# Kernel optimization log

Hardware: AMD Instinct MI355X
Metric: run time of the kernel (lower is better)

## Reference

```python
"""One layer of a hybrid diffusion / flow-matching backbone over latent tokens.

Two parallel token-mixer branches read the same adaLN-modulated, RMS-normalised input:
  A) FNet-style Fourier mixing: real part of the 2-D DFT over (positions, group channels), 4 channel groups.
  B) 2-D neighbourhood attention (NATTEN style) over the latent grid: a clamped min(8, ROWS) x 16 window of
     latent keys plus ALL context keys in one softmax; learned per-head 2-D relative position bias, QK-norm,
     2-D axial rotary on latent queries / keys.
Each branch carries a SiLU gate path (Mamba-block widening), is projected to D_MODEL, and the branches are merged
by per-channel sigmoid gates computed from the input (Griffin-style), followed by one output projection.
Context tokens form an un-noised prefix of the same trunk (same weights, modulated by c_ctx) and only read context.

Inputs:  x (BATCH, SEQ, D_MODEL), c (BATCH, D_MODEL), ctx (BATCH, CTX_LEN, D_MODEL), c_ctx (D_MODEL,), per-layer weights.
Output:  latent stream (BATCH, SEQ, D_MODEL).
"""
import jax, jax.numpy as jnp
from jax import lax

D_MODEL = 2048
BATCH = 8
SEQ = 2048
DEPTH = 1

GRID_W = 64
CTX_LEN = 256
N_HEADS = 16
HEAD_DIM = D_MODEL // N_HEADS
ATTN_WIDTH = N_HEADS * HEAD_DIM
F_GROUPS = 4
F_GROUP_DIM = D_MODEL // 8
F_WIDTH = F_GROUPS * F_GROUP_DIM
MAX_WIN_R = 8
WIN_C = 16
ROT_PER_AXIS = HEAD_DIM // 2
ROPE_BASE = 10000.0
EPS = 1e-6

OFF_ZF = F_WIDTH
OFF_Q = 2 * F_WIDTH
OFF_K = OFF_Q + ATTN_WIDTH
OFF_V = OFF_K + ATTN_WIDTH
OFF_ZA = OFF_V + ATTN_WIDTH
OFF_GF = OFF_ZA + ATTN_WIDTH
OFF_GA = OFF_GF + D_MODEL
IN_WIDTH = OFF_GA + D_MODEL
SPLIT_POINTS = (OFF_ZF, OFF_Q, OFF_K, OFF_V, OFF_ZA, OFF_GF, OFF_GA)


def _rms(x):
    xf = x.astype(jnp.float32)
    return (xf * lax.rsqrt(jnp.mean(xf * xf, axis=-1, keepdims=True) + EPS)).astype(x.dtype)


def _qk_norm(x, gain):
    return _rms(x) * gain.astype(x.dtype)


def _heads(t):
    B, N, _ = t.shape
    return t.reshape(B, N, N_HEADS, HEAD_DIM).transpose(0, 2, 1, 3)


def _merge_heads(t):
    B, H, N, Dh = t.shape
    return t.transpose(0, 2, 1, 3).reshape(B, N, H * Dh)


def _axial_rope(n_tok):
    t = jnp.arange(n_tok)
    pos = jnp.stack([t // GRID_W, t % GRID_W], axis=-1).astype(jnp.float32)
    n_freq = ROT_PER_AXIS // 2
    inv_freq = ROPE_BASE ** (-jnp.arange(n_freq, dtype=jnp.float32) / n_freq)
    ang = pos[..., None] * inv_freq
    return jnp.cos(ang), jnp.sin(ang)


def _apply_rope(x, cos, sin):
    B, H, N, Dh = x.shape
    xr = x.reshape(B, H, N, 2, 2, ROT_PER_AXIS // 2)
    x0, x1 = xr[..., 0, :], xr[..., 1, :]
    cos = cos.astype(x.dtype)
    sin = sin.astype(x.dtype)
    out = jnp.stack([x0 * cos - x1 * sin, x1 * cos + x0 * sin], axis=-2)
    return out.reshape(B, H, N, Dh)


def _fourier_mix(u):
    B, N, _ = u.shape
    ug = u.reshape(B, N, F_GROUPS, F_GROUP_DIM).astype(jnp.float32)
    y = jnp.fft.fft2(ug, axes=(1, 3), norm="ortho").real
    return y.reshape(B, N, F_WIDTH).astype(u.dtype)


def _merge_branches(u_f, z_f, o, z_a, g_f, g_a, w_f_out, w_a_out, w_out):
    y_f = (_fourier_mix(u_f) * jax.nn.silu(z_f)) @ w_f_out
    y_a = (o * jax.nn.silu(z_a)) @ w_a_out
    y = jax.nn.sigmoid(g_f) * y_f + jax.nn.sigmoid(g_a) * y_a
    return y @ w_out


def _neighbourhood_attention(q, k, v, k_ctx, v_ctx, rpb):
    B, H, S, Dh = q.shape
    rows = S // GRID_W
    win_r = min(MAX_WIN_R, rows)
    scale = HEAD_DIM ** -0.5
    qg = q.reshape(B, H, rows, GRID_W, Dh)
    kg = k.reshape(B, H, rows, GRID_W, Dh)
    vg = v.reshape(B, H, rows, GRID_W, Dh)
    cols = jnp.arange(GRID_W)
    col_start = jnp.clip(cols - WIN_C // 2, 0, GRID_W - WIN_C)
    col_idx = col_start[:, None] + jnp.arange(WIN_C)[None, :]
    dc_idx = col_idx - cols[:, None] + (WIN_C - 1)

    def one_row(r):
        r_start = jnp.clip(r - win_r // 2, 0, rows - win_r)
        q_r = lax.dynamic_index_in_dim(qg, r, axis=2, keepdims=False)
        k_band = lax.dynamic_slice_in_dim(kg, r_start, win_r, axis=2)
        v_band = lax.dynamic_slice_in_dim(vg, r_start, win_r, axis=2)
        k_nb = k_band[:, :, :, col_idx, :]
        v_nb = v_band[:, :, :, col_idx, :]
        dr_idx = r_start + jnp.arange(win_r) - r + (MAX_WIN_R - 1)
        bias = rpb[:, dr_idx[:, None, None], dc_idx[None, :, :]]
        bias = bias.transpose(0, 2, 1, 3).reshape(H, GRID_W, win_r * WIN_C).astype(jnp.float32)
        s_loc = jnp.einsum('bhqd,bhiqjd->bhqij', q_r, k_nb).reshape(B, H, GRID_W, win_r * WIN_C)
        s_ctx = jnp.einsum('bhqd,bhld->bhql', q_r, k_ctx)
        logits = jnp.concatenate([s_loc.astype(jnp.float32) * scale + bias,
                                  s_ctx.astype(jnp.float32) * scale], axis=-1)
        p = jax.nn.softmax(logits, axis=-1).astype(v.dtype)
        n_loc = win_r * WIN_C
        p_loc = p[..., :n_loc].reshape(B, H, GRID_W, win_r, WIN_C)
        p_ctx = p[..., n_loc:]
        return (jnp.einsum('bhqij,bhiqjd->bhqd', p_loc, v_nb)
                + jnp.einsum('bhql,bhld->bhqd', p_ctx, v_ctx))

    out = lax.map(one_row, jnp.arange(rows))
    return out.transpose(1, 2, 0, 3, 4).reshape(B, H, S, Dh)


def _latent_mixer(h, k_ctx, v_ctx, w_in, q_gain, k_gain, rpb, w_f_out, w_a_out, w_out):
    S = h.shape[1]
    u_f, z_f, q, k, v, z_a, g_f, g_a = jnp.split(h @ w_in, SPLIT_POINTS, axis=-1)
    cos, sin = _axial_rope(S)
    q = _apply_rope(_qk_norm(_heads(q), q_gain), cos, sin)
    k = _apply_rope(_qk_norm(_heads(k), k_gain), cos, sin)
    o = _merge_heads(_neighbourhood_attention(q, k, _heads(v), k_ctx, v_ctx, rpb))
    return _merge_branches(u_f, z_f, o, z_a, g_f, g_a, w_f_out, w_a_out, w_out)


def _context_kv(h_ctx, w_in, k_gain):
    k, v = jnp.split(h_ctx @ w_in[:, OFF_K:OFF_ZA], [ATTN_WIDTH], axis=-1)
    return _qk_norm(_heads(k), k_gain), _heads(v)


def _context_mixer(h_ctx, w_in, q_gain, k_gain, w_f_out, w_a_out, w_out):
    u_f, z_f, q, k, v, z_a, g_f, g_a = jnp.split(h_ctx @ w_in, SPLIT_POINTS, axis=-1)
    q = _qk_norm(_heads(q), q_gain)
    k = _qk_norm(_heads(k), k_gain)
    v = _heads(v)
    logits = jnp.einsum('bhqd,bhkd->bhqk', q, k).astype(jnp.float32) * (HEAD_DIM ** -0.5)
    p = jax.nn.softmax(logits, axis=-1).astype(v.dtype)
    o = _merge_heads(jnp.einsum('bhqk,bhkd->bhqd', p, v))
    return _merge_branches(u_f, z_f, o, z_a, g_f, g_a, w_f_out, w_a_out, w_out), k, v


def setup_inputs(seed: int = 0) -> dict:
    key = jax.random.key(seed)
    ks = jax.random.split(key, 14)
    f32 = jnp.float32
    nrm = lambda k, shape, s: jax.random.normal(k, shape, f32) * s
    return {
        "x": nrm(ks[0], (BATCH, SEQ, D_MODEL), 1.0),
        "c": nrm(ks[1], (BATCH, D_MODEL), 1.0),
        "ctx": nrm(ks[2], (BATCH, CTX_LEN, D_MODEL), 1.0),
        "c_ctx": nrm(ks[3], (D_MODEL,), 1.0),
        "w_mod": nrm(ks[4], (DEPTH, D_MODEL, 3 * D_MODEL), D_MODEL ** -0.5),
        "b_mod": nrm(ks[5], (DEPTH, 3 * D_MODEL), 0.02),
        "w_in": nrm(ks[6], (DEPTH, D_MODEL, IN_WIDTH), D_MODEL ** -0.5),
        "q_gain": 1.0 + nrm(ks[7], (DEPTH, HEAD_DIM), 0.02),
        "k_gain": 1.0 + nrm(ks[8], (DEPTH, HEAD_DIM), 0.02),
        "rpb": nrm(ks[9], (DEPTH, N_HEADS, 2 * MAX_WIN_R - 1, 2 * WIN_C - 1), 0.1),
        "w_f_out": nrm(ks[10], (DEPTH, F_WIDTH, D_MODEL), F_WIDTH ** -0.5),
        "w_a_out": nrm(ks[11], (DEPTH, ATTN_WIDTH, D_MODEL), ATTN_WIDTH ** -0.5),
        "w_out": nrm(ks[12], (DEPTH, D_MODEL, D_MODEL), D_MODEL ** -0.5),
    }


def reference(x, c, ctx, c_ctx, w_mod, b_mod, w_in, q_gain, k_gain, rpb, w_f_out, w_a_out, w_out):
    silu_c = jax.nn.silu(c)
    silu_cc = jax.nn.silu(c_ctx)
    for l in range(DEPTH):
        mod_x = silu_c @ w_mod[l] + b_mod[l]
        mod_c = silu_cc @ w_mod[l] + b_mod[l]
        shift_x, scale_x, gate_x = jnp.split(mod_x[:, None, :], 3, axis=-1)
        shift_c, scale_c, gate_c = jnp.split(mod_c, 3, axis=-1)
        h_ctx = _rms(ctx) * (1.0 + scale_c) + shift_c
        h_x = _rms(x) * (1.0 + scale_x) + shift_x
        if l < DEPTH - 1:
            y_ctx, k_ctx, v_ctx = _context_mixer(h_ctx, w_in[l], q_gain[l], k_gain[l],
                                                 w_f_out[l], w_a_out[l], w_out[l])
            ctx_next = ctx + gate_c * y_ctx
        else:
            k_ctx, v_ctx = _context_kv(h_ctx, w_in[l], k_gain[l])
            ctx_next = ctx
        y_x = _latent_mixer(h_x, k_ctx, v_ctx, w_in[l], q_gain[l], k_gain[l], rpb[l],
                            w_f_out[l], w_a_out[l], w_out[l])
        x = x + gate_x * y_x
        ctx = ctx_next
    return x
```

## Files before the change

### kernel.hip

```cpp
#include <hip/hip_runtime.h>
#include <stdint.h>
#include <string.h>
#include <stdio.h>

typedef unsigned short bf16_t;
typedef short bf16x8 __attribute__((ext_vector_type(8)));
typedef float f32x4 __attribute__((ext_vector_type(4)));
typedef unsigned u32x4 __attribute__((ext_vector_type(4)));
typedef unsigned u32x2 __attribute__((ext_vector_type(2)));

constexpr int D = 2048, NB = 8, S = 2048, L = 256, NH = 16, HD = 128, FW = 1024, INW = 14336;
constexpr int OFF_ZF = 1024, OFF_Q = 2048, OFF_K = 4096, OFF_V = 6144, OFF_ZA = 8192, OFF_GF = 10240, OFF_GA = 12288;
constexpr size_t MiB = 1u << 20;
constexpr float QSCALE = 0.08838834764831845f * 1.4426950408889634f;
constexpr size_t WS_UZ = 0, WS_Q = 64 * MiB, WS_K = 128 * MiB, WS_V = 192 * MiB, WS_SZA = 256 * MiB, WS_SGF = 320 * MiB, WS_SGA = 384 * MiB,
                 WS_KC = 448 * MiB, WS_VC = 456 * MiB, WS_WFA = 464 * MiB, WS_WO = 476 * MiB, WS_DFTA = 484 * MiB,
                 WS_CTL = 500 * MiB, WS_MOD = 501 * MiB, WS_ROPE = 502 * MiB, WS_CS = 503 * MiB, WS_MODP = 504 * MiB, WS_END = 512 * MiB;
constexpr size_t DO_H = 0, DO_HC = 64 * MiB, DO_WIN = 72 * MiB, DO_PQT = 0;

__device__ __forceinline__ unsigned f2bf(float f) { unsigned u = __float_as_uint(f); return (u + 0x7fffu + ((u >> 16) & 1u)) >> 16; }
__device__ __forceinline__ float bf2f(unsigned h) { return __uint_as_float(h << 16); }
__device__ __forceinline__ float silu_f(float z) { return z / (1.0f + expf(-z)); }
__device__ __forceinline__ float sigm_f(float z) { return 1.0f / (1.0f + expf(-z)); }
__device__ __forceinline__ float wave_sum(float v) {
#pragma unroll
    for (int o = 1; o < 64; o <<= 1) v += __shfl_xor(v, o);
    return v;
}
__device__ __forceinline__ float wave_max(float v) {
#pragma unroll
    for (int o = 1; o < 64; o <<= 1) v = fmaxf(v, __shfl_xor(v, o));
    return v;
}

#define LAS __attribute__((address_space(3)))
#define GAS __attribute__((address_space(1)))
typedef GAS unsigned gu32;
#define RLX_AGENT __ATOMIC_RELAXED, __HIP_MEMORY_SCOPE_AGENT
#define LDS_WAIT() asm volatile("s_waitcnt lgkmcnt(0)" ::: "memory")
#define VM_WAIT() asm volatile("s_waitcnt vmcnt(0)" ::: "memory")
constexpr int NWAVES = 8;
constexpr int RING_BYTES = 131072, LDSCTL_OFF = RING_BYTES, MISC_OFF = LDSCTL_OFF + 320, XCH_OFF = LDSCTL_OFF + 1024, LDS_BYTES = 147456;
constexpr int CW_BAR = 4096;

#define XB_TMO      128
#define XB_XCNT(j)  (256  + 64 * (j))
#define XB_XSUB(j)  (1280 + 64 * (j))
#define XB_XGEN(j)  (2304 + 64 * (j))
#define XB_TOP      3328
#define XB_TOPGEN   3392
#define XCD_BAR_WORDS 3456
#define XB_SPIN_CAP (1u << 18)
__device__ __forceinline__ unsigned xb_ld(unsigned* p)              { return __hip_atomic_load(p, __ATOMIC_RELAXED, __HIP_MEMORY_SCOPE_AGENT); }
__device__ __forceinline__ unsigned xb_add(unsigned* p, unsigned v) { return __hip_atomic_fetch_add(p, v, __ATOMIC_RELAXED, __HIP_MEMORY_SCOPE_AGENT); }
__device__ __forceinline__ unsigned xb_xcc_id() { return (unsigned)__builtin_amdgcn_s_getreg((3 << 11) | 20) & 0xFu; }
#define XB_SPIN(cond, bar) do { unsigned _sp = 0; while (cond) { __builtin_amdgcn_s_sleep(1); \
    if ((++_sp & 255u) == 0u) { if (xb_ld(&(bar)[XB_TMO])) break; if (_sp > XB_SPIN_CAP) { atomicAdd(&(bar)[XB_TMO], 1u); break; } } } } while (0)
struct XcdBarrier { unsigned* bar; unsigned x; volatile LAS unsigned* st; };
__device__ __forceinline__ XcdBarrier xcd_barrier_post(unsigned* bar, volatile LAS unsigned* st) {
    XcdBarrier b; b.bar = bar; b.x = xb_xcc_id(); b.st = st;
    if (threadIdx.x == 0) (void)xb_add(&bar[XB_XCNT(b.x)], 1u);
    return b;
}
__device__ __forceinline__ void xcd_barrier_complete(unsigned* bar, unsigned x, unsigned& nloc, unsigned& nx) {
    const unsigned G = gridDim.x * gridDim.y * gridDim.z;
    unsigned sum, cnt, mine, sp = 0u;
    for (;;) {
        sum = 0u; cnt = 0u; mine = 0u;
#pragma unroll
        for (unsigned j = 0; j < 16; ++j) { const unsigned c = xb_ld(&bar[XB_XCNT(j)]); sum += c; cnt += (c > 0u) ? 1u : 0u; mine = (j == x) ? c : mine; }
        if (sum == G) break;
        __builtin_amdgcn_s_sleep(1);
        if ((++sp & 255u) == 0u) { if (xb_ld(&bar[XB_TMO])) break; if (sp > XB_SPIN_CAP) { atomicAdd(&bar[XB_TMO], 1u); break; } }
    }
    nloc = mine > 0u ? mine : 1u; nx = cnt > 0u ? cnt : 1u;
}
__device__ __forceinline__ void xcd_barrier(const XcdBarrier& b) {
    asm volatile("s_waitcnt vmcnt(0)" ::: "memory");
    __syncthreads();
    if (threadIdx.x == 0) {
        unsigned* bar = b.bar;
        __builtin_amdgcn_s_waitcnt(0);
        unsigned nloc = b.st[0], nx = b.st[1];
        if (nloc == 0u) { xcd_barrier_complete(bar, b.x, nloc, nx); b.st[0] = nloc; b.st[1] = nx; }
        const unsigned old = xb_add(&bar[XB_XSUB(b.x)], 1u);
        const unsigned gen = old / nloc;
        if (old + 1u == (gen + 1u) * nloc) {
            __builtin_amdgcn_fence(__ATOMIC_RELEASE, "agent");
            asm volatile("s_waitcnt vmcnt(0)" ::: "memory");
            const unsigned og = xb_add(&bar[XB_TOP], 1u);
            const unsigned tg = og / nx;
            if (og + 1u == (tg + 1u) * nx) xb_add(&bar[XB_TOPGEN], 1u);
            else XB_SPIN(xb_ld(&bar[XB_TOPGEN]) == tg, bar);
            __builtin_amdgcn_fence(__ATOMIC_ACQUIRE, "agent");
            xb_add(&bar[XB_XGEN(b.x)], 1u);
            asm volatile("s_waitcnt vmcnt(0)" ::: "memory");
        } else {
            XB_SPIN(xb_ld(&bar[XB_XGEN(b.x)]) == gen, bar);
            __builtin_amdgcn_fence(__ATOMIC_ACQUIRE, "agent");
            asm volatile("s_waitcnt vmcnt(0)" ::: "memory");
        }
    }
    __syncthreads();
}

namespace pg8 {
constexpr int BM = 256, BK = 64, HALF = 128, HTB = HALF * BK * 2, STAGE_BYTES = 8 * HTB;
__host__ __device__ __forceinline__ int lds_byte(int r, int c) { const int st = (r >> 4) * 2 + (c >> 5), rr = r & 15, cc = c & 31, ob = rr * 64 + cc * 2; return st * 1024 + (ob ^ (((ob >> 9) & 1) << 5)); }
__host__ __device__ __forceinline__ void stage_rc(int b, int& R, int& C) { const int st = b / 1024, sb = b % 1024, swz = sb ^ (((sb >> 9) & 1) << 5); R = (st >> 1) * 16 + swz / 64; C = (st & 1) * 32 + (swz % 64) / 2; }
__host__ __device__ __forceinline__ int perm32(int rho) { const int n = rho >> 4, i = rho & 15; return 8 * (i >> 2) + 4 * n + (i & 3); }
struct Unit { int pm, pn, x0, x1, nt, keep; long aoff, boff; };
struct Gemm { const bf16_t* A; const bf16_t* Bt; int lda, ldb; };
__device__ __forceinline__ unsigned cvt_pk_bf16(float lo, float hi) { unsigned r; asm volatile("v_cvt_pk_bf16_f32 %0, %1, %2" : "=v"(r) : "v"(lo), "v"(hi)); return r; }

template <class Epi, class Sched>
__device__ __forceinline__ void gemm_phase(LAS unsigned char* lds, const Gemm g, const Sched& S, const Epi& E) {
    int tid = threadIdx.x; asm volatile("" : "+v"(tid));
    const int wid = __builtin_amdgcn_readfirstlane(tid >> 6), lane = tid & 63, wr = wid >> 2, wc = wid & 3, fr = lane & 15, fq = lane >> 4;
    unsigned voffA[2], voffB[2];
#pragma unroll
    for (int i = 0; i < 2; ++i) { int R, C; stage_rc(tid * 16 + i * 8192, R, C); const int Rb = 64 * (R >> 5) + perm32(R & 31);
        voffA[i] = (unsigned)(R * g.lda + C) * 2u; voffB[i] = (unsigned)(Rb * g.ldb + C) * 2u; }
    const size_t kstep = (size_t)(BK * 2);
    const size_t hstepA = (size_t)HALF * g.lda * 2, hstepB = (size_t)32 * g.ldb * 2;
    const unsigned ldsw = (unsigned)wid * 1024u;
    const int aoff = lds_byte(wr * 64 + fr, fq * 8), boff = lds_byte(wc * 32 + fr, fq * 8);
#define PG8_SA(b, h) (((b) * 2 + (h)) * HTB)
#define PG8_SB(b, h) ((4 + (b) * 2 + (h)) * HTB)
#define PG8_STAGE(bufoff, gbase, voff) do { _Pragma("unroll") for (int _i = 0; _i < 2; ++_i) \
        __builtin_amdgcn_global_load_lds((const unsigned*)((const char*)(gbase) + (voff)[_i]), (LAS unsigned*)(lds + (bufoff) + ldsw + _i * 8192), 16, 0, 0); } while (0)
#define PG8_LDA(dst, b, h) do { _Pragma("unroll") for (int m = 0; m < 4; ++m) _Pragma("unroll") for (int k = 0; k < 2; ++k) dst[m][k] = *(const LAS bf16x8*)(lds + PG8_SA(b, h) + aoff + m * 2048 + k * 1024); } while (0)
#define PG8_LDB(dst, b, h) do { _Pragma("unroll") for (int n = 0; n < 2; ++n) _Pragma("unroll") for (int k = 0; k < 2; ++k) dst[n][k] = *(const LAS bf16x8*)(lds + PG8_SB(b, h) + boff + n * 2048 + k * 1024); } while (0)
#define PG8_MMA(ai, bj, At, Bt) do { __builtin_amdgcn_s_setprio(1); _Pragma("unroll") for (int m = 0; m < 4; ++m) _Pragma("unroll") for (int n = 0; n < 2; ++n) _Pragma("unroll") for (int k = 0; k < 2; ++k) \
        acc[ai][bj][m][n] = __builtin_amdgcn_mfma_f32_16x16x32_bf16(Bt[n][k], At[m][k], acc[ai][bj][m][n], 0, 0, 0); __builtin_amdgcn_s_setprio(0); } while (0)
#define PG8_WAIT_V(n) asm volatile("s_waitcnt vmcnt(" #n ")" ::: "memory")
#define PG8_WAIT_L(n) asm volatile("s_waitcnt lgkmcnt(" #n ")" ::: "memory")
#define PG8_BAR __builtin_amdgcn_s_barrier()
#define PG8_SCHED __builtin_amdgcn_sched_barrier(0)
    Unit cur, nxt; int ui = 0;
    if (!S.next(0, cur)) return;
    f32x4 acc[2][2][4][2];
#pragma unroll
    for (int a = 0; a < 2; ++a)
#pragma unroll
        for (int b = 0; b < 2; ++b)
#pragma unroll
            for (int m = 0; m < 4; ++m)
#pragma unroll
                for (int n = 0; n < 2; ++n) acc[a][b][m][n] = (f32x4){0.f, 0.f, 0.f, 0.f};
    bf16x8 At[4][2], B0[2][2], B1[2][2];
    const char* cA = (const char*)g.A + cur.aoff; const char* cB = (const char*)g.Bt + cur.boff;
    PG8_STAGE(PG8_SB(0, 0), cB, voffB); PG8_STAGE(PG8_SB(0, 1), cB + hstepB, voffB); PG8_STAGE(PG8_SA(0, 0), cA, voffA); PG8_STAGE(PG8_SA(0, 1), cA + hstepA, voffA);
    if (wr == 1) PG8_BAR;
    PG8_WAIT_V(2); PG8_BAR;
    PG8_STAGE(PG8_SB(1, 0), cB + kstep, voffB); PG8_STAGE(PG8_SA(1, 0), cA + kstep, voffA); PG8_STAGE(PG8_SB(1, 1), cB + hstepB + kstep, voffB);
    PG8_WAIT_V(6); PG8_BAR;
    for (;;) {
        const bool has_next = S.next(ui + 1, nxt);
        const char* nA = has_next ? (const char*)g.A + nxt.aoff : cA; const char* nB = has_next ? (const char*)g.Bt + nxt.boff : cB;
        int nt = cur.nt; asm volatile("" : "+s"(nt));
        for (int t = 0; t < nt; t += 2) {
            const bool last = (t == nt - 2);
            const char* a1 = cA + (size_t)(t + 1) * kstep;
            const char* a2 = last ? nA : cA + (size_t)(t + 2) * kstep; const char* b2 = last ? nB : cB + (size_t)(t + 2) * kstep;
            const char* a3 = a2 + kstep; const char* b3 = b2 + kstep;
            PG8_LDB(B0, 0, 0); PG8_LDB(B1, 0, 1); PG8_SCHED; PG8_LDA(At, 0, 0); PG8_STAGE(PG8_SA(1, 1), a1 + hstepA, voffA);
            PG8_WAIT_V(8); PG8_WAIT_L(0); PG8_BAR; PG8_MMA(0, 0, At, B0); PG8_MMA(0, 1, At, B1); PG8_BAR; PG8_SCHED;
            PG8_LDA(At, 0, 1); PG8_STAGE(PG8_SB(0, 0), b2, voffB); PG8_STAGE(PG8_SB(0, 1), b2 + hstepB, voffB); PG8_STAGE(PG8_SA(0, 0), a2, voffA);
            PG8_WAIT_V(8); PG8_WAIT_L(0); PG8_BAR; PG8_MMA(1, 0, At, B0); PG8_MMA(1, 1, At, B1); PG8_BAR; PG8_SCHED;
            PG8_LDB(B0, 1, 0); PG8_LDB(B1, 1, 1); PG8_SCHED; PG8_LDA(At, 1, 0); PG8_STAGE(PG8_SA(0, 1), a2 + hstepA, voffA);
            PG8_WAIT_V(8); PG8_WAIT_L(0); PG8_BAR; PG8_MMA(0, 0, At, B0); PG8_MMA(0, 1, At, B1); PG8_BAR; PG8_SCHED;
            PG8_LDA(At, 1, 1); PG8_STAGE(PG8_SB(1, 0), b3, voffB); PG8_STAGE(PG8_SB(1, 1), b3 + hstepB, voffB); PG8_STAGE(PG8_SA(1, 0), a3, voffA);
            PG8_WAIT_V(8); PG8_WAIT_L(0); PG8_BAR; PG8_MMA(1, 0, At, B0); PG8_MMA(1, 1, At, B1); PG8_BAR; PG8_SCHED;
        }
        if (wr == 0) PG8_BAR;
        E(acc, cur, wr, wc, fr, fq, lds, wid, lane);
        if (!has_next) break;
        if (!cur.keep) {
#pragma unroll
        for (int a = 0; a < 2; ++a)
#pragma unroll
            for (int b = 0; b < 2; ++b)
#pragma unroll
                for (int m = 0; m < 4; ++m)
#pragma unroll
                    for (int n = 0; n < 2; ++n) acc[a][b][m][n] = (f32x4){0.f, 0.f, 0.f, 0.f};
        }
        cur = nxt; cA = nA; cB = nB; ++ui;
        if (wr == 1) PG8_BAR;
    }
    PG8_WAIT_V(0);
    PG8_BAR;
#undef PG8_SA
#undef PG8_SB
#undef PG8_STAGE
#undef PG8_LDA
#undef PG8_LDB
#undef PG8_MMA
#undef PG8_WAIT_V
#undef PG8_WAIT_L
#undef PG8_BAR
#undef PG8_SCHED
}
}

__device__ __forceinline__ float fast_sigm(float z) { return __builtin_amdgcn_rcpf(1.0f + __builtin_amdgcn_exp2f(-1.4426950408889634f * z)); }
__device__ __forceinline__ float fast_silu(float z) { return z * fast_sigm(z); }

struct SchedInproj {
    int G, c;
    __device__ __forceinline__ bool next(int i, pg8::Unit& u) const {
        const long L = (long)i * G + c; if (L >= 3712) return false;
        if (L < 3584) { const int xcd = (int)(L & 7), off = (int)(L >> 3); u.pm = 8 * xcd + (off & 7); u.pn = off >> 3; }
        else { const int q = (int)L - 3584; u.pm = 64 + (q & 7); u.pn = 16 + (q >> 3); }
        u.x0 = 0; u.x1 = 0; u.nt = D / 64; u.keep = 0; u.aoff = (long)u.pm * 256 * D * 2; u.boff = (long)u.pn * 256 * D * 2; return true;
    }
};
struct EpiInproj {
    unsigned char* ws; const float* qg; const float* kg; const float2* rope;
    __device__ __forceinline__ void operator()(f32x4 (&acc)[2][2][4][2], const pg8::Unit& u, int wr, int wc, int fr, int fq, LAS unsigned char* lds, int wid, int lane) const {
        const bool isctx = u.pm >= 64;
        const int blk = u.pn >> 3;
        const int act = (blk == 0) ? ((u.pn >= 4) ? 1 : 0) : (blk == 1 || blk == 2) ? 3 : (blk == 3) ? 0 : (blk == 4) ? 1 : 2;
        bf16_t* dst; int row0;
        if (!isctx) { dst = (bf16_t*)(ws + (size_t)blk * 64 * MiB); row0 = u.pm * 256; }
        else { dst = (bf16_t*)(ws + (blk == 2 ? WS_KC : WS_VC)); row0 = (u.pm - 64) * 256; }
        const int colb = (u.pn & 7) * 256 + wc * 64 + 8 * fq;
        if (act != 3) {
#pragma unroll
            for (int ai = 0; ai < 2; ++ai)
#pragma unroll
                for (int m = 0; m < 4; ++m) {
                    bf16_t* rowp = dst + (size_t)(row0 + ai * 128 + wr * 64 + m * 16 + fr) * D + colb;
#pragma unroll
                    for (int bj = 0; bj < 2; ++bj) {
                        f32x4 v0 = acc[ai][bj][m][0], v1 = acc[ai][bj][m][1];
                        if (act == 1) { v0[0] = fast_silu(v0[0]); v0[1] = fast_silu(v0[1]); v0[2] = fast_silu(v0[2]); v0[3] = fast_silu(v0[3]); v1[0] = fast_silu(v1[0]); v1[1] = fast_silu(v1[1]); v1[2] = fast_silu(v1[2]); v1[3] = fast_silu(v1[3]); }
                        else if (act == 2) { v0[0] = fast_sigm(v0[0]); v0[1] = fast_sigm(v0[1]); v0[2] = fast_sigm(v0[2]); v0[3] = fast_sigm(v0[3]); v1[0] = fast_sigm(v1[0]); v1[1] = fast_sigm(v1[1]); v1[2] = fast_sigm(v1[2]); v1[3] = fast_sigm(v1[3]); }
                        u32x4 w; w[0] = pg8::cvt_pk_bf16(v0[0], v0[1]); w[1] = pg8::cvt_pk_bf16(v0[2], v0[3]); w[2] = pg8::cvt_pk_bf16(v1[0], v1[1]); w[3] = pg8::cvt_pk_bf16(v1[2], v1[3]);
                        __builtin_nontemporal_store(w, (u32x4*)(rowp + bj * 32));
                    }
                }
            return;
        }
        LAS float* X = (LAS float*)(lds + XCH_OFF);
#pragma unroll
        for (int ai = 0; ai < 2; ++ai)
#pragma unroll
            for (int m = 0; m < 4; ++m) {
                float ss = 0.f;
#pragma unroll
                for (int bj = 0; bj < 2; ++bj)
#pragma unroll
                    for (int n = 0; n < 2; ++n) { const f32x4 v = acc[ai][bj][m][n]; ss += (v[0] * v[0] + v[1] * v[1]) + (v[2] * v[2] + v[3] * v[3]); }
                ss += __shfl_xor(ss, 16); ss += __shfl_xor(ss, 32);
                if (fq == 0) X[wid * 128 + ai * 64 + m * 16 + fr] = ss;
            }
        asm volatile("s_waitcnt lgkmcnt(0)" ::: "memory"); __builtin_amdgcn_s_barrier(); asm volatile("" ::: "memory");
        const int ax = wc & 1;
        const float* gain = (blk == 1 ? qg : kg) + ax * 64 + 8 * fq;
        const f32x4 g00 = *(const f32x4*)(gain), g01 = *(const f32x4*)(gain + 4), g10 = *(const f32x4*)(gain + 32), g11 = *(const f32x4*)(gain + 36);
        const float post = (blk == 1) ? QSCALE : 1.0f;
#pragma unroll
        for (int ai = 0; ai < 2; ++ai)
#pragma unroll
            for (int m = 0; m < 4; ++m) {
                const int ridx = ai * 64 + m * 16 + fr;
                const float tot = X[wid * 128 + ridx] + X[(wid ^ 1) * 128 + ridx];
                const float rs = post / sqrtf(tot * (1.0f / HD) + 1e-6f);
                f32x4 x0a = acc[ai][0][m][0] * g00 * rs, x0b = acc[ai][0][m][1] * g01 * rs, x1a = acc[ai][1][m][0] * g10 * rs, x1b = acc[ai][1][m][1] * g11 * rs;
                if (!isctx) {
                    const int t = (row0 + ai * 128 + wr * 64 + m * 16 + fr) & (S - 1);
                    const int pos = ax ? (t & 63) : (t >> 6);
                    const f32x4* rp = (const f32x4*)(rope + pos * 32 + 8 * fq);
                    const f32x4 c0 = rp[0], c1 = rp[1], c2 = rp[2], c3 = rp[3];
                    f32x4 y0a, y0b, y1a, y1b;
                    y0a[0] = x0a[0] * c0[0] - x1a[0] * c0[1]; y1a[0] = x1a[0] * c0[0] + x0a[0] * c0[1];
                    y0a[1] = x0a[1] * c0[2] - x1a[1] * c0[3]; y1a[1] = x1a[1] * c0[2] + x0a[1] * c0[3];
                    y0a[2] = x0a[2] * c1[0] - x1a[2] * c1[1]; y1a[2] = x1a[2] * c1[0] + x0a[2] * c1[1];
                    y0a[3] = x0a[3] * c1[2] - x1a[3] * c1[3]; y1a[3] = x1a[3] * c1[2] + x0a[3] * c1[3];
                    y0b[0] = x0b[0] * c2[0] - x1b[0] * c2[1]; y1b[0] = x1b[0] * c2[0] + x0b[0] * c2[1];
                    y0b[1] = x0b[1] * c2[2] - x1b[1] * c2[3]; y1b[1] = x1b[1] * c2[2] + x0b[1] * c2[3];
                    y0b[2] = x0b[2] * c3[0] - x1b[2] * c3[1]; y1b[2] = x1b[2] * c3[0] + x0b[2] * c3[1];
                    y0b[3] = x0b[3] * c3[2] - x1b[3] * c3[3]; y1b[3] = x1b[3] * c3[2] + x0b[3] * c3[3];
                    x0a = y0a; x0b = y0b; x1a = y1a; x1b = y1b;
                }
                bf16_t* rowp = dst + (size_t)(row0 + ai * 128 + wr * 64 + m * 16 + fr) * D + colb;
                u32x4 w0, w1;
                w0[0] = pg8::cvt_pk_bf16(x0a[0], x0a[1]); w0[1] = pg8::cvt_pk_bf16(x0a[2], x0a[3]); w0[2] = pg8::cvt_pk_bf16(x0b[0], x0b[1]); w0[3] = pg8::cvt_pk_bf16(x0b[2], x0b[3]);
                w1[0] = pg8::cvt_pk_bf16(x1a[0], x1a[1]); w1[1] = pg8::cvt_pk_bf16(x1a[2], x1a[3]); w1[2] = pg8::cvt_pk_bf16(x1b[0], x1b[1]); w1[3] = pg8::cvt_pk_bf16(x1b[2], x1b[3]);
                __builtin_nontemporal_store(w0, (u32x4*)(rowp)); __builtin_nontemporal_store(w1, (u32x4*)(rowp + 32));
            }
    }
};

struct SchedChan {
    int G, c;
    __device__ __forceinline__ bool next(int i, pg8::Unit& u) const {
        const long L = (long)i * G + c; if (L >= 512) return false;
        const int part = (int)(L & 1), g = (int)((L >> 1) & 3), pnt = (int)(L >> 3);
        u.pm = part; u.pn = pnt; u.x0 = g; u.x1 = 0; u.nt = 4; u.keep = 0; u.aoff = (long)part * 256 * 256 * 2; u.boff = ((long)pnt * 256 * D + g * 256) * 2; return true;
    }
};
struct EpiChan {
    bf16_t* PQt;
    __device__ __forceinline__ void operator()(f32x4 (&acc)[2][2][4][2], const pg8::Unit& u, int wr, int wc, int fr, int fq, LAS unsigned char*, int, int) const {
        const int b = u.pn >> 3, n0 = (u.pn & 7) * 256, part = u.pm, g = u.x0;
        bf16_t* base = PQt + ((size_t)(b * 1024 + g * 256) * 4096 + part * 2048 + n0 + wc * 64 + 8 * fq);
#pragma unroll
        for (int ai = 0; ai < 2; ++ai)
#pragma unroll
            for (int m = 0; m < 4; ++m) {
                bf16_t* rowp = base + (size_t)(ai * 128 + wr * 64 + m * 16 + fr) * 4096;
#pragma unroll
                for (int bj = 0; bj < 2; ++bj) { const f32x4 v0 = acc[ai][bj][m][0], v1 = acc[ai][bj][m][1];
                    u32x4 w; w[0] = pg8::cvt_pk_bf16(v0[0], v0[1]); w[1] = pg8::cvt_pk_bf16(v0[2], v0[3]); w[2] = pg8::cvt_pk_bf16(v1[0], v1[1]); w[3] = pg8::cvt_pk_bf16(v1[2], v1[3]);
                    *(u32x4*)(rowp + bj * 32) = w; }
            }
    }
};
struct SchedPos {
    int G, c;
    __device__ __forceinline__ bool next(int i, pg8::Unit& u) const {
        const long L = (long)i * G + c; if (L >= 256) return false;
        const int b = (int)(L >> 5), pm = (int)((L & 31) >> 2), pn = (int)(L & 3);
        u.pm = pm; u.pn = pn; u.x0 = b; u.x1 = 0; u.nt = 64; u.keep = 0; u.aoff = (long)pm * 256 * 4096 * 2; u.boff = ((long)b * 1024 + pn * 256) * 4096 * 2; return true;
    }
};
__device__ __forceinline__ float bflo(unsigned w) { return __uint_as_float(w << 16); }
__device__ __forceinline__ float bfhi(unsigned w) { return __uint_as_float(w & 0xffff0000u); }
struct EpiPos {
    bf16_t* UZ;
    __device__ __forceinline__ void operator()(f32x4 (&acc)[2][2][4][2], const pg8::Unit& u, int wr, int wc, int fr, int fq, LAS unsigned char*, int, int) const {
        bf16_t* base = UZ + ((size_t)(u.x0 * S + u.pm * 256) * D + OFF_ZF + u.pn * 256 + wc * 64 + 8 * fq);
#pragma unroll
        for (int ai = 0; ai < 2; ++ai)
#pragma unroll
            for (int m = 0; m < 4; ++m) {
                bf16_t* rowp = base + (size_t)(ai * 128 + wr * 64 + m * 16 + fr) * D;
#pragma unroll
                for (int bj = 0; bj < 2; ++bj) { const f32x4 v0 = acc[ai][bj][m][0], v1 = acc[ai][bj][m][1];
                    const u32x4 z = *(const u32x4*)(rowp + bj * 32);
                    u32x4 w; w[0] = pg8::cvt_pk_bf16(v0[0] * bflo(z[0]), v0[1] * bfhi(z[0])); w[1] = pg8::cvt_pk_bf16(v0[2] * bflo(z[1]), v0[3] * bfhi(z[1]));
                    w[2] = pg8::cvt_pk_bf16(v1[0] * bflo(z[2]), v1[1] * bfhi(z[2])); w[3] = pg8::cvt_pk_bf16(v1[2] * bflo(z[3]), v1[3] * bfhi(z[3]));
                    *(u32x4*)(rowp + bj * 32) = w; }
            }
    }
};
struct SchedRows {
    int G, c;
    __device__ __forceinline__ bool next(int i, pg8::Unit& u) const {
        const long L = (long)i * G + c; if (L >= 512) return false;
        const int xcd = (int)(L & 7), off = (int)(L >> 3);
        u.pm = 8 * xcd + (off & 7); u.pn = off >> 3; u.x0 = 0; u.x1 = 0; u.nt = D / 64; u.keep = 0; u.aoff = (long)u.pm * 256 * D * 2; u.boff = (long)u.pn * 256 * D * 2; return true;
    }
};
struct SchedY {
    int G, c; long a2off;
    __device__ __forceinline__ bool next(int i, pg8::Unit& u) const {
        const int seg = i & 1; const long L = (long)(i >> 1) * G + c; if (L >= 512) return false;
        const int xcd = (int)(L & 7), off = (int)(L >> 3);
        u.pm = 8 * xcd + (off & 7); u.pn = off >> 3; u.x0 = seg; u.x1 = 0; u.nt = seg ? 32 : 16; u.keep = seg ? 0 : 1;
        u.aoff = (long)u.pm * 256 * D * 2 + (seg ? a2off : 0); u.boff = (long)u.pn * 256 * 3072 * 2 + (seg ? 1024 * 2 : 0); return true;
    }
};
struct EpiY {
    bf16_t* SGF; const bf16_t* SGA;
    __device__ __forceinline__ void mid(f32x4 (&acc)[2][2][4][2], const pg8::Unit& u, int wr, int wc, int fr, int fq) const {
        const size_t base = (size_t)(u.pm * 256 + wr * 64 + fr) * D + u.pn * 256 + wc * 64 + 8 * fq;
#pragma unroll
        for (int ai = 0; ai < 2; ++ai)
#pragma unroll
            for (int m = 0; m < 4; ++m)
#pragma unroll
                for (int bj = 0; bj < 2; ++bj) {
                    const size_t o = base + (size_t)(ai * 128 + m * 16) * D + bj * 32;
                    const u32x4 gf = *(const u32x4*)(SGF + o), ga = *(const u32x4*)(SGA + o);
                    f32x4& v0 = acc[ai][bj][m][0]; f32x4& v1 = acc[ai][bj][m][1];
                    v0[0] *= bflo(gf[0]) * __builtin_amdgcn_rcpf(bflo(ga[0])); v0[1] *= bfhi(gf[0]) * __builtin_amdgcn_rcpf(bfhi(ga[0]));
                    v0[2] *= bflo(gf[1]) * __builtin_amdgcn_rcpf(bflo(ga[1])); v0[3] *= bfhi(gf[1]) * __builtin_amdgcn_rcpf(bfhi(ga[1]));
                    v1[0] *= bflo(gf[2]) * __builtin_amdgcn_rcpf(bflo(ga[2])); v1[1] *= bfhi(gf[2]) * __builtin_amdgcn_rcpf(bfhi(ga[2]));
                    v1[2] *= bflo(gf[3]) * __builtin_amdgcn_rcpf(bflo(ga[3])); v1[3] *= bfhi(gf[3]) * __builtin_amdgcn_rcpf(bfhi(ga[3]));
                    if (bj == 1) asm volatile("" ::: "memory");
                }
    }
    __device__ __forceinline__ void operator()(f32x4 (&acc)[2][2][4][2], const pg8::Unit& u, int wr, int wc, int fr, int fq, LAS unsigned char*, int, int) const {
        if (u.x0 == 0) { mid(acc, u, wr, wc, fr, fq); return; }
        const size_t base = (size_t)(u.pm * 256 + wr * 64 + fr) * D + u.pn * 256 + wc * 64 + 8 * fq;
#pragma unroll
        for (int ai = 0; ai < 2; ++ai)
#pragma unroll
            for (int m = 0; m < 4; ++m)
#pragma unroll
                for (int bj = 0; bj < 2; ++bj) {
                    const size_t o = base + (size_t)(ai * 128 + m * 16) * D + bj * 32;
                    const u32x4 ga = *(const u32x4*)(SGA + o);
                    const f32x4 v0 = acc[ai][bj][m][0], v1 = acc[ai][bj][m][1];
                    u32x4 w; w[0] = pg8::cvt_pk_bf16(v0[0] * bflo(ga[0]), v0[1] * bfhi(ga[0])); w[1] = pg8::cvt_pk_bf16(v0[2] * bflo(ga[1]), v0[3] * bfhi(ga[1]));
                    w[2] = pg8::cvt_pk_bf16(v1[0] * bflo(ga[2]), v1[1] * bfhi(ga[2])); w[3] = pg8::cvt_pk_bf16(v1[2] * bflo(ga[3]), v1[3] * bfhi(ga[3]));
                    *(u32x4*)(SGF + o) = w;
                }
    }
};
struct EpiOut {
    const float* x; const float* mod; float* out;
    __device__ __forceinline__ void operator()(f32x4 (&acc)[2][2][4][2], const pg8::Unit& u, int wr, int wc, int fr, int fq, LAS unsigned char*, int, int) const {
        const int col = u.pn * 256 + wc * 64 + 8 * fq;
        const float* gate = mod + (size_t)(u.pm >> 3) * 3 * D + 2 * D + col;
        f32x4 gt[2][2];
#pragma unroll
        for (int bj = 0; bj < 2; ++bj) { gt[bj][0] = *(const f32x4*)(gate + bj * 32); gt[bj][1] = *(const f32x4*)(gate + bj * 32 + 4); }
#pragma unroll
        for (int ai = 0; ai < 2; ++ai)
#pragma unroll
            for (int m = 0; m < 4; ++m) {
                const size_t o = (size_t)(u.pm * 256 + ai * 128 + wr * 64 + m * 16 + fr) * D + col;
#pragma unroll
                for (int bj = 0; bj < 2; ++bj)
#pragma unroll
                    for (int n = 0; n < 2; ++n) { const f32x4 xv = __builtin_nontemporal_load((const f32x4*)(x + o + bj * 32 + n * 4)); __builtin_nontemporal_store(xv + gt[bj][n] * acc[ai][bj][m][n], (f32x4*)(out + o + bj * 32 + n * 4)); }
            }
    }
};

namespace natt {
typedef short v4i16_t __attribute__((ext_vector_type(4)));
__device__ __forceinline__ v4i16_t vtr(const LAS unsigned char* p) { return __builtin_amdgcn_ds_read_tr16_b64_v4i16((LAS v4i16_t*)p); }
struct Tensors { const bf16_t* Q; bf16_t* O; const bf16_t* K; const bf16_t* V; const bf16_t* KC; const bf16_t* VC; const bf16_t* SZA; const float* rpb; const float* shift; };

__device__ __forceinline__ void pair(const LAS unsigned char* Kb, const LAS unsigned char* Vb, int keybase, const bf16x8 (&qf)[4], f32x4 (&o)[8], float& lsum,
                                     int fr, int fq, bool local, const int (&dcv)[2][4], const LAS float* Trow, float shift) {
    f32x4 sx = (f32x4){0.f, 0.f, 0.f, 0.f}, sy = (f32x4){0.f, 0.f, 0.f, 0.f};
    const int krow = keybase + fr;
#pragma unroll
    for (int ks = 0; ks < 4; ++ks) {
        const int pos = ((4 * ks + fq) ^ (krow & 15)) * 16;
        const bf16x8 kx = *(const LAS bf16x8*)(Kb + krow * 256 + pos), ky = *(const LAS bf16x8*)(Kb + (krow + 16) * 256 + pos);
        sx = __builtin_amdgcn_mfma_f32_16x16x32_bf16(kx, qf[ks], sx, 0, 0, 0);
        sy = __builtin_amdgcn_mfma_f32_16x16x32_bf16(ky, qf[ks], sy, 0, 0, 0);
    }
    float px[4], py[4];
#pragma unroll
    for (int j = 0; j < 4; ++j) {
        if (local) {
            const int ix = dcv[0][j], iy = dcv[1][j];
            const float bx = Trow[ix < 0 ? 0 : ix], by = Trow[iy < 0 ? 0 : iy];
            px[j] = ix < 0 ? 0.f : __builtin_amdgcn_exp2f(sx[j] + bx - shift);
            py[j] = iy < 0 ? 0.f : __builtin_amdgcn_exp2f(sy[j] + by - shift);
        } else { px[j] = __builtin_amdgcn_exp2f(sx[j] - shift); py[j] = __builtin_amdgcn_exp2f(sy[j] - shift); }
    }
    lsum += ((px[0] + px[1]) + (px[2] + px[3])) + ((py[0] + py[1]) + (py[2] + py[3]));
    u32x4 pw; pw[0] = pg8::cvt_pk_bf16(px[0], px[1]); pw[1] = pg8::cvt_pk_bf16(px[2], px[3]); pw[2] = pg8::cvt_pk_bf16(py[0], py[1]); pw[3] = pg8::cvt_pk_bf16(py[2], py[3]);
    const bf16x8 pb = __builtin_bit_cast(bf16x8, pw);
    const int vrow = keybase + 4 * fq + (fr >> 2), sw = (vrow & 7) << 1;
    const LAS unsigned char* vp = Vb + vrow * 256 + (fr & 1) * 8;
    const int ch = (fr & 3) >> 1;
#pragma unroll
    for (int db = 0; db < 8; ++db) {
        const int pos = ((2 * db + ch) ^ sw) * 16;
        const v4i16_t vx = vtr(vp + pos), vy = vtr(vp + 16 * 256 + pos);
        const bf16x8 vf = (bf16x8){vx[0], vx[1], vx[2], vx[3], vy[0], vy[1], vy[2], vy[3]};
        o[db] = __builtin_amdgcn_mfma_f32_16x16x32_bf16(vf, pb, o[db], 0, 0, 0);
    }
}

__device__ __forceinline__ void attn_phase(LAS unsigned char* lds, const Tensors& T, int vcu) {
    int tid = threadIdx.x; asm volatile("" : "+v"(tid));
    const int lane = tid & 63, wid = __builtin_amdgcn_readfirstlane(tid >> 6), fr = lane & 15, fq = lane >> 4;
    const int bh = vcu >> 1, b = bh >> 4, h = bh & 15;
    LAS float* Tb = (LAS float*)(lds + XCH_OFF);
    for (int i = tid; i < 465; i += NWAVES * 64) Tb[i] = T.rpb[h * 465 + i] * 1.4426950408889634f;
    const float shift = T.shift[0];
    const int s = wid & 3, wq = wid >> 2;
    const int cw = (s == 0) ? 0 : (s == 1) ? 8 : (s == 2) ? 24 : 32;
    const int c = 16 * s + fr, cst = min(max(c - 8, 0), 48);
    int dcv[2][4];
#pragma unroll
    for (int blk = 0; blk < 2; ++blk)
#pragma unroll
        for (int j = 0; j < 4; ++j) { const int kc = cw + 16 * blk + 4 * fq + j; dcv[blk][j] = (kc >= cst && kc < cst + 16) ? (kc - c + 15) : -1; }
    const bool isV = wid >= 4;
    const int drow = 16 * (wid & 3) + (lane >> 4), dp = lane & 15;
    for (int ui = 0; ui < 8; ++ui) {
        const int rp = (vcu & 1) * 8 + ui, r0 = 2 * rp, qrow = r0 + wq;
        const int rs0 = min(max(r0 - 4, 0), 24), rs1 = min(max(r0 - 3, 0), 24), rsq = wq ? rs1 : rs0;
        const int ntile = 4 + (rs1 + 8 - rs0);
        const size_t qtok = (size_t)b * S + qrow * 64 + 16 * s + fr;
        const bf16_t* qp = T.Q + qtok * D + h * HD; bf16_t* op = T.O + qtok * D + h * HD;
        bf16x8 qf[4];
#pragma unroll
        for (int ks = 0; ks < 4; ++ks) qf[ks] = *(const bf16x8*)(qp + 32 * ks + 8 * fq);
        f32x4 o[8];
#pragma unroll
        for (int db = 0; db < 8; ++db) o[db] = (f32x4){0.f, 0.f, 0.f, 0.f};
        float lsum = 0.f;
#define NATT_ISSUE(j) do { const int j_ = (j); const bf16_t* src_; \
            if (j_ < 4) src_ = (isV ? T.VC : T.KC) + ((size_t)b * L + 64 * j_) * D + h * HD; \
            else src_ = (isV ? T.V : T.K) + ((size_t)b * S + (rs0 + j_ - 4) * 64) * D + h * HD; \
            LAS unsigned char* dst_ = lds + (j_ & 1) * 32768 + (isV ? 16384 : 0) + (wid & 3) * 4096; \
            _Pragma("unroll") for (int e_ = 0; e_ < 4; ++e_) { const int row_ = drow + 4 * e_; const int c_ = isV ? (dp ^ ((row_ & 7) << 1)) : (dp ^ (row_ & 15)); \
                __builtin_amdgcn_global_load_lds((const unsigned*)(src_ + (size_t)row_ * D + c_ * 8), (LAS unsigned*)(dst_ + e_ * 1024), 16, 0, 0); } } while (0)
        NATT_ISSUE(0);
        for (int j = 0; j < ntile; ++j) {
            asm volatile("s_waitcnt vmcnt(0) lgkmcnt(0)" ::: "memory"); __builtin_amdgcn_s_barrier(); asm volatile("" ::: "memory");
            if (j + 1 < ntile) NATT_ISSUE(j + 1);
            const LAS unsigned char* Kb = lds + (j & 1) * 32768; const LAS unsigned char* Vb = Kb + 16384;
            if (j < 4) {
                pair(Kb, Vb, 0, qf, o, lsum, fr, fq, false, dcv, Tb, shift);
                pair(Kb, Vb, 32, qf, o, lsum, fr, fq, false, dcv, Tb, shift);
            } else {
                const int kr = rs0 + j - 4;
                if (kr >= rsq && kr < rsq + 8) pair(Kb, Vb, cw, qf, o, lsum, fr, fq, true, dcv, Tb + (kr - qrow + 7) * 31, shift);
            }
        }
#undef NATT_ISSUE
        asm volatile("s_waitcnt lgkmcnt(0)" ::: "memory"); __builtin_amdgcn_s_barrier(); asm volatile("" ::: "memory");
        lsum += __shfl_xor(lsum, 16); lsum += __shfl_xor(lsum, 32);
        const float inv = 1.0f / lsum;
        const bf16_t* zp = T.SZA + qtok * D + h * HD + 4 * fq;
#pragma unroll
        for (int db = 0; db < 8; ++db) {
            const u32x2 z = *(const u32x2*)(zp + 16 * db);
            u32x2 w; w[0] = pg8::cvt_pk_bf16(o[db][0] * inv * bflo(z[0]), o[db][1] * inv * bfhi(z[0])); w[1] = pg8::cvt_pk_bf16(o[db][2] * inv * bflo(z[1]), o[db][3] * inv * bfhi(z[1]));
            *(u32x2*)(op + 16 * db + 4 * fq) = w;
        }
    }
}
}

#ifndef REP_P0
#define REP_P0 1
#endif
#ifndef REP_P1
#define REP_P1 1
#endif
#ifndef REP_P2
#define REP_P2 1
#endif
#ifndef REP_P3C
#define REP_P3C 1
#endif
#ifndef REP_ATT
#define REP_ATT 1
#endif
#ifndef REP_P6
#define REP_P6 1
#endif

struct MArgs { const float* in[13]; float* out; unsigned char* ws; int ph_lo, ph_hi, li, pad; };
struct Frame {
    LAS unsigned char* lds; volatile LAS unsigned* MISC; unsigned* ctl; int tid, lane, wave, vcu, G;
};
__device__ __forceinline__ unsigned pk2(float lo, float hi) { return f2bf(lo) | (f2bf(hi) << 16); }

__device__ __forceinline__ void p0_transpose_item(const float* W, int N, bf16_t* WT, int ldo, int koff, int k0, int n0, int lane) {
    f32x4 v[16];
    const float* src = W + (size_t)k0 * N + n0 + 4 * lane;
#pragma unroll
    for (int kk = 0; kk < 16; ++kk) v[kk] = __builtin_nontemporal_load((const f32x4*)(src + (size_t)kk * N));
#pragma unroll
    for (int j = 0; j < 4; ++j) {
        u32x4 a, b;
        a[0] = pk2(v[0][j], v[1][j]); a[1] = pk2(v[2][j], v[3][j]); a[2] = pk2(v[4][j], v[5][j]); a[3] = pk2(v[6][j], v[7][j]);
        b[0] = pk2(v[8][j], v[9][j]); b[1] = pk2(v[10][j], v[11][j]); b[2] = pk2(v[12][j], v[13][j]); b[3] = pk2(v[14][j], v[15][j]);
        bf16_t* dst = WT + (size_t)(n0 + 4 * lane + j) * ldo + koff + k0;
        *(u32x4*)dst = a; *(u32x4*)(dst + 8) = b;
    }
}
__device__ __forceinline__ void p0_mod_item(const float* c, const float* cctx, const float* wmod, const float* bmod, float* mod, LAS unsigned char* lds, int item, int wave, int lane) {
    LAS float* scr = (LAS float*)(lds + wave * 16384);
    LAS f32x4* red = (LAS f32x4*)(lds + 131072 + 1024);
    const int j0 = item * 16, fq = lane >> 4, fr = lane & 15, k0 = wave * 256;
    const float* wp = wmod + (size_t)(k0 + fq) * (3 * D) + j0 + fr;
    float w[64];
#pragma unroll
    for (int i = 0; i < 64; ++i) w[i] = __builtin_nontemporal_load(wp + (size_t)(4 * i) * (3 * D));
#pragma unroll 4
    for (int i = 0; i < 64; ++i) { const int idx = i * 64 + lane, b = idx >> 8, kk = idx & 255; float v = 0.f; if (b < 9) { const float z = (b < 8) ? c[b * D + k0 + kk] : cctx[k0 + kk]; v = z / (1.0f + __expf(-z)); } scr[idx] = v; }
    LDS_WAIT(); asm volatile("" ::: "memory");
    f32x4 acc0 = (f32x4){0.f, 0.f, 0.f, 0.f}, acc1 = (f32x4){0.f, 0.f, 0.f, 0.f};
#pragma unroll
    for (int i = 0; i < 64; i += 2) {
        acc0 = __builtin_amdgcn_mfma_f32_16x16x4f32(scr[fr * 256 + 4 * i + fq], w[i], acc0, 0, 0, 0);
        acc1 = __builtin_amdgcn_mfma_f32_16x16x4f32(scr[fr * 256 + 4 * i + 4 + fq], w[i + 1], acc1, 0, 0, 0);
    }
    red[wave * 64 + lane] = acc0 + acc1;
    __syncthreads();
    if (wave == 0) {
        f32x4 t = red[lane];
#pragma unroll
        for (int ww = 1; ww < 8; ++ww) t += red[ww * 64 + lane];
#pragma unroll
        for (int r = 0; r < 4; ++r) { const int b = 4 * fq + r; if (b < 9) mod[b * 3 * D + j0 + fr] = t[r] + bmod[j0 + fr]; }
    }
    __syncthreads();
}
__device__ __forceinline__ void p0_table_item(float2* rope, bf16_t* CS, bf16_t* DFTA, const float* qg, const float* kg, const float* rpbp, float* shiftp, int item, int lane) {
    if (item == 0) {
        for (int i = 0; i < 32; ++i) { const int gid = i * 64 + lane, pos = gid >> 5, j = gid & 31;
            const float invf = exp2f(-(float)j * 0.41524101186092029f); const float ang = (float)pos * invf; float sn, cs; sincosf(ang, &sn, &cs);
            rope[gid] = make_float2(cs, sn); }
        float mq = fmaxf(fabsf(qg[lane]), fabsf(qg[lane + 64])), mk = fmaxf(fabsf(kg[lane]), fabsf(kg[lane + 64])), mb = 0.f;
        for (int i = lane; i < NH * 465; i += 64) mb = fmaxf(mb, rpbp[i]);
        mq = wave_max(mq); mk = wave_max(mk); mb = wave_max(mb);
        if (lane == 0) shiftp[0] = (11.313708498984761f * mq * mk + mb) * 1.4426950408889634f;
    } else if (item <= 32) {
        const int base = (item - 1) * 4096;
#pragma unroll
        for (int i = 0; i < 8; ++i) { const int e0 = base + (i * 64 + lane) * 8; unsigned w[4];
#pragma unroll
            for (int q = 0; q < 4; ++q) { float v[2];
#pragma unroll
                for (int z = 0; z < 2; ++z) { const int e = e0 + 2 * q + z, part = e >> 16, cp = (e >> 8) & 255, cc = e & 255, mm = (cp * cc) & 255;
                    const float rev = (float)mm * (1.0f / 256.0f); v[z] = (part == 0 ? __builtin_amdgcn_cosf(rev) : __builtin_amdgcn_sinf(rev)) * 0.0625f; }
                w[q] = pk2(v[0], v[1]); }
            *(u32x4*)(CS + e0) = (u32x4){w[0], w[1], w[2], w[3]}; }
    } else {
        const int k1 = item - 33;
#pragma unroll
        for (int i = 0; i < 8; ++i) { const int kk0 = (i * 64 + lane) * 8; unsigned w[4];
#pragma unroll
            for (int q = 0; q < 4; ++q) { float v[2];
#pragma unroll
                for (int z = 0; z < 2; ++z) { const int kk = kk0 + 2 * q + z, part = kk >> 11, n = kk & 2047, mm = (k1 * n) & 2047;
                    const float rev = (float)mm * (1.0f / 2048.0f); v[z] = (part == 0 ? __builtin_amdgcn_cosf(rev) : -__builtin_amdgcn_sinf(rev)) * 0.022097086912079608f; }
                w[q] = pk2(v[0], v[1]); }
            *(u32x4*)(DFTA + (size_t)k1 * 4096 + kk0) = (u32x4){w[0], w[1], w[2], w[3]}; }
    }
}
__device__ __forceinline__ void p1_hnorm_row(const float* src, const float* shift, const float* scale, bf16_t* dst, int lane) {
    f32x4 v[8]; float ss = 0.f;
#pragma unroll
    for (int j = 0; j < 8; ++j) { v[j] = *(const f32x4*)(src + (j * 64 + lane) * 4); ss += (v[j][0] * v[j][0] + v[j][1] * v[j][1]) + (v[j][2] * v[j][2] + v[j][3] * v[j][3]); }
    ss = wave_sum(ss);
    const float rstd = 1.0f / sqrtf(ss * (1.0f / D) + 1e-6f);
#pragma unroll
    for (int j = 0; j < 8; ++j) {
        const int k = (j * 64 + lane) * 4;
        const f32x4 sc = *(const f32x4*)(scale + k), sh = *(const f32x4*)(shift + k);
        u32x2 o;
        o[0] = pk2(v[j][0] * rstd * (1.f + sc[0]) + sh[0], v[j][1] * rstd * (1.f + sc[1]) + sh[1]);
        o[1] = pk2(v[j][2] * rstd * (1.f + sc[2]) + sh[2], v[j][3] * rstd * (1.f + sc[3]) + sh[3]);
        *(u32x2*)(dst + k) = o;
    }
}

__global__ void __launch_bounds__(NWAVES * 64, 2) mega_fwd(MArgs args) {
    extern __shared__ __attribute__((aligned(16))) unsigned char lds_raw[];
    Frame F;
    F.lds = (LAS unsigned char*)lds_raw;
    F.MISC = (volatile LAS unsigned*)(F.lds + MISC_OFF);
    F.tid = threadIdx.x; F.lane = F.tid & 63; F.wave = __builtin_amdgcn_readfirstlane(F.tid >> 6);
    F.G = gridDim.x; { const int bx = blockIdx.x; F.vcu = (F.G % 8 == 0) ? (bx % 8) * (F.G / 8) + bx / 8 : bx; }
    unsigned char* ws = args.ws; unsigned char* dob = (unsigned char*)args.out;
    F.ctl = (unsigned*)(ws + WS_CTL);
    const float* x = args.in[0]; const float* c = args.in[1]; const float* ctx = args.in[2]; const float* cctx = args.in[3];
    const float* wmod = args.in[4]; const float* bmod = args.in[5]; const float* win = args.in[6];
    const float* qg = args.in[7]; const float* kg = args.in[8]; const float* rpb = args.in[9];
    float* shiftp = (float*)(ws + WS_ROPE + 65536);
    const float* wf = args.in[10]; const float* wa = args.in[11]; const float* wo = args.in[12];
    bf16_t* Wfa_t = (bf16_t*)(ws + WS_WFA); bf16_t* Wo_t = (bf16_t*)(ws + WS_WO); bf16_t* DFTA = (bf16_t*)(ws + WS_DFTA); bf16_t* CS = (bf16_t*)(ws + WS_CS);
    float* mod = (float*)(ws + WS_MOD); float2* rope = (float2*)(ws + WS_ROPE);
    bf16_t* H = (bf16_t*)(dob + DO_H); bf16_t* Win_t = (bf16_t*)(dob + DO_WIN);
    for (int u = F.tid; u < (LDS_BYTES - LDSCTL_OFF) / 4; u += NWAVES * 64) ((LAS unsigned*)(F.lds + LDSCTL_OFF))[u] = 0u;
    __syncthreads();
    XcdBarrier bar = xcd_barrier_post(F.ctl + CW_BAR + args.li * XCD_BAR_WORDS, F.MISC + 8);
    const int lo = args.ph_lo, hi = args.ph_hi;
#define IN(k) (lo <= (k) && (k) < hi)
#define BOTH(k) (IN(k) && IN((k) + 1))

    for (int rep = 0; rep < REP_P0; ++rep) if (IN(0)) {
        for (int it = F.vcu; it < 384; it += F.G) p0_mod_item(c, cctx, wmod, bmod, mod, F.lds, it, F.wave, F.lane);
        for (int it = F.wave * F.G + F.vcu; it < 33 + 2048; it += F.G * NWAVES) p0_table_item(rope, CS, DFTA, qg, kg, rpb, shiftp, it, F.lane);
        {   constexpr int I_WIN = 16 * 56, I_WO = 16 * 8, I_WA = 16 * 8, I_WF = 8 * 8;
            for (int wi = F.vcu; wi < I_WIN + I_WO + I_WA + I_WF; wi += F.G) {
                int r = wi;
                if (r < I_WIN) { const int kb = r & 15, nb = r >> 4; p0_transpose_item(win, INW, Win_t, D, 0, kb * 128 + F.wave * 16, nb * 256, F.lane); continue; } r -= I_WIN;
                if (r < I_WO) { const int kb = r & 15, nb = r >> 4; p0_transpose_item(wo, D, Wo_t, D, 0, kb * 128 + F.wave * 16, nb * 256, F.lane); continue; } r -= I_WO;
                if (r < I_WA) { const int kb = r & 15, nb = r >> 4; p0_transpose_item(wa, D, Wfa_t, 3072, 1024, kb * 128 + F.wave * 16, nb * 256, F.lane); continue; } r -= I_WA;
                { const int kb = r & 7, nb = r >> 3; p0_transpose_item(wf, D, Wfa_t, 3072, 0, kb * 128 + F.wave * 16, nb * 256, F.lane); }
            } }
        if (BOTH(0)) xcd_barrier(bar);
    }
    for (int rep = 0; rep < REP_P1; ++rep) if (IN(1)) {
        const int gw = F.vcu * NWAVES + F.wave, NGW = F.G * NWAVES;
        for (int row = gw; row < NB * S + NB * L; row += NGW) {
            const float* src; int mb;
            if (row < NB * S) { src = x + (size_t)row * D; mb = row / S; } else { src = ctx + (size_t)(row - NB * S) * D; mb = 8; }
            p1_hnorm_row(src, mod + (size_t)mb * 3 * D, mod + (size_t)mb * 3 * D + D, H + (size_t)row * D, F.lane);
        }
        if (BOTH(1)) xcd_barrier(bar);
    }
    for (int rep = 0; rep < REP_P2; ++rep) if (IN(2)) {
        pg8::Gemm g{H, Win_t, D, D};
        SchedInproj Sc{F.G, (int)blockIdx.x};
        EpiInproj E{ws, qg, kg, rope};
        pg8::gemm_phase<EpiInproj, SchedInproj>(F.lds, g, Sc, E);
        if (BOTH(2)) xcd_barrier(bar);
    }
    if (IN(3)) {
        pg8::Gemm g{CS, (const bf16_t*)(ws + WS_UZ), 256, D};
        SchedChan Sc{F.G, (int)blockIdx.x};
        EpiChan E{(bf16_t*)(dob + DO_PQT)};
        for (int rep = 0; rep < REP_P3C; ++rep) pg8::gemm_phase<EpiChan, SchedChan>(F.lds, g, Sc, E);
        natt::Tensors AT{(const bf16_t*)(ws + WS_Q), (bf16_t*)(ws + WS_Q), (const bf16_t*)(ws + WS_K), (const bf16_t*)(ws + WS_V), (const bf16_t*)(ws + WS_KC), (const bf16_t*)(ws + WS_VC), (const bf16_t*)(ws + WS_SZA), rpb, shiftp};
        for (int rep = 1; rep < REP_ATT; ++rep) { natt::Tensors AD = AT; AD.O = (bf16_t*)(dob + 64 * MiB); natt::attn_phase(F.lds, AD, F.vcu); }
        natt::attn_phase(F.lds, AT, F.vcu);
        if (BOTH(3)) xcd_barrier(bar);
    }
    if (IN(4)) {
        pg8::Gemm g{DFTA, (const bf16_t*)(dob + DO_PQT), 4096, 4096};
        SchedPos Sc{F.G, F.vcu};
        EpiPos E{(bf16_t*)(ws + WS_UZ)};
        pg8::gemm_phase<EpiPos, SchedPos>(F.lds, g, Sc, E);
        if (BOTH(4)) xcd_barrier(bar);
    }
    if (IN(5)) {
        pg8::Gemm g{(const bf16_t*)(ws + WS_UZ) + OFF_ZF, Wfa_t, D, 3072};
        SchedY Sc{F.G, (int)blockIdx.x, (long)(WS_Q - WS_UZ) - (long)OFF_ZF * 2};
        EpiY E{(bf16_t*)(ws + WS_SGF), (const bf16_t*)(ws + WS_SGA)};
        pg8::gemm_phase<EpiY, SchedY>(F.lds, g, Sc, E);
        if (BOTH(5)) xcd_barrier(bar);
    }
    for (int rep = 0; rep < REP_P6; ++rep) if (IN(6)) {
        pg8::Gemm g{(const bf16_t*)(ws + WS_SGF), Wo_t, D, D};
        SchedRows Sc{F.G, (int)blockIdx.x};
        EpiOut E{x, mod, args.out};
        pg8::gemm_phase<EpiOut, SchedRows>(F.lds, g, Sc, E);
    }
#undef IN
#undef BOTH
}

extern "C" void kernel_launch(void* const* d_in, const int* in_sizes, int n_in, void* d_out, int out_size, void* d_ws, size_t ws_size, hipStream_t stream) {
    unsigned char* ws = (unsigned char*)d_ws;
    if (ws_size < WS_END || n_in != 13) return;
    static int grid = 0;
    if (grid == 0) {
        int dev = 0, cus = 0, per_cu = 0;
        if (hipGetDevice(&dev) != hipSuccess || hipDeviceGetAttribute(&cus, hipDeviceAttributeMultiprocessorCount, dev) != hipSuccess) { grid = -1; return; }
        if (hipFuncSetAttribute((const void*)mega_fwd, hipFuncAttributeMaxDynamicSharedMemorySize, LDS_BYTES) != hipSuccess) { grid = -1; return; }
        if (hipOccupancyMaxActiveBlocksPerMultiprocessor(&per_cu, (const void*)mega_fwd, NWAVES * 64, LDS_BYTES) != hipSuccess || per_cu < 1) { fprintf(stderr, "occupancy query: %d\n", per_cu); grid = -1; return; }
        (void)hipGetLastError();
        grid = cus;
    }
    if (grid != 256) return;
    (void)hipMemsetAsync(ws + WS_CTL, 0, 1 * MiB, stream);
    MArgs a; memset(&a, 0, sizeof(a));
    for (int i = 0; i < 13; ++i) a.in[i] = (const float*)d_in[i];
    a.out = (float*)d_out; a.ws = ws; a.ph_lo = 0; a.ph_hi = 7; a.li = 0;
    hipLaunchKernelGGL(mega_fwd, dim3(grid), dim3(NWAVES * 64), LDS_BYTES, stream, a);
}
```

Before: 1.808 ms.

## Fold Fourier channel DFT into input projection weights and stage stores via LDS

Rewrites the Fourier branch so the channel-DFT is folded into the U-projection weights (CS times Wuf gives WPQ), and the position DFT now works on a half-size K using an even/odd paired normalized input plus a per-batch correction term PN. The U columns are no longer produced by the in-projection GEMM. Epilogue stores are routed through a per-wave LDS staging area so each wave writes full contiguous rows, and weight-transpose and normalization loops are software pipelined. This aims to cut DFT GEMM FLOPs and memory traffic and improve store coalescing. In exchange it adds extra small GEMM phases, one more barrier, more LDS, and a more complex numerical path.

```diff
diff --git a/kernel.hip b/kernel.hip
--- a/kernel.hip
+++ b/kernel.hip
@@ -1,7 +1,6 @@
 #include <hip/hip_runtime.h>
 #include <stdint.h>
 #include <string.h>
-#include <stdio.h>
 
 typedef unsigned short bf16_t;
 typedef short bf16x8 __attribute__((ext_vector_type(8)));
@@ -13,10 +12,10 @@
 constexpr int OFF_ZF = 1024, OFF_Q = 2048, OFF_K = 4096, OFF_V = 6144, OFF_ZA = 8192, OFF_GF = 10240, OFF_GA = 12288;
 constexpr size_t MiB = 1u << 20;
 constexpr float QSCALE = 0.08838834764831845f * 1.4426950408889634f;
-constexpr size_t WS_UZ = 0, WS_Q = 64 * MiB, WS_K = 128 * MiB, WS_V = 192 * MiB, WS_SZA = 256 * MiB, WS_SGF = 320 * MiB, WS_SGA = 384 * MiB,
-                 WS_KC = 448 * MiB, WS_VC = 456 * MiB, WS_WFA = 464 * MiB, WS_WO = 476 * MiB, WS_DFTA = 484 * MiB,
-                 WS_CTL = 500 * MiB, WS_MOD = 501 * MiB, WS_ROPE = 502 * MiB, WS_CS = 503 * MiB, WS_MODP = 504 * MiB, WS_END = 512 * MiB;
-constexpr size_t DO_H = 0, DO_HC = 64 * MiB, DO_WIN = 72 * MiB, DO_PQT = 0;
+constexpr size_t WS_ZFC = 0, WS_PQT = 32 * MiB, WS_Q = 64 * MiB, WS_HEO = 64 * MiB, WS_K = 128 * MiB, WS_V = 192 * MiB, WS_SZA = 256 * MiB, WS_SGF = 320 * MiB, WS_SGA = 384 * MiB,
+                 WS_KC = 448 * MiB, WS_VC = 456 * MiB, WS_WFA = 464 * MiB, WS_WO = 476 * MiB, WS_DFTA = 484 * MiB, WS_WPQ = 492 * MiB,
+                 WS_CTL = 500 * MiB, WS_MOD = 501 * MiB, WS_ROPE = 502 * MiB, WS_CS = 503 * MiB, WS_PN = 504 * MiB, WS_END = 512 * MiB;
+constexpr size_t DO_H = 0, DO_HC = 64 * MiB, DO_WIN = 72 * MiB, DO_WUF = 72 * MiB;
 
 __device__ __forceinline__ unsigned f2bf(float f) { unsigned u = __float_as_uint(f); return (u + 0x7fffu + ((u >> 16) & 1u)) >> 16; }
 __device__ __forceinline__ float bf2f(unsigned h) { return __uint_as_float(h << 16); }
@@ -40,7 +39,7 @@
 #define LDS_WAIT() asm volatile("s_waitcnt lgkmcnt(0)" ::: "memory")
 #define VM_WAIT() asm volatile("s_waitcnt vmcnt(0)" ::: "memory")
 constexpr int NWAVES = 8;
-constexpr int RING_BYTES = 131072, LDSCTL_OFF = RING_BYTES, MISC_OFF = LDSCTL_OFF + 320, XCH_OFF = LDSCTL_OFF + 1024, LDS_BYTES = 147456;
+constexpr int RING_BYTES = 131072, LDSCTL_OFF = RING_BYTES, MISC_OFF = LDSCTL_OFF + 320, XCH_OFF = LDSCTL_OFF + 1024, STG_OFF = XCH_OFF + 4096, LDS_BYTES = 163840;
 constexpr int CW_BAR = 4096;
 
 #define XB_TMO      128
@@ -207,12 +206,32 @@
 __device__ __forceinline__ float fast_sigm(float z) { return __builtin_amdgcn_rcpf(1.0f + __builtin_amdgcn_exp2f(-1.4426950408889634f * z)); }
 __device__ __forceinline__ float fast_silu(float z) { return z * fast_sigm(z); }
 
+
+template <bool F32 = false>
+__device__ __forceinline__ void store_rows(LAS unsigned char* scr, unsigned char* g0  , size_t row_bytes, int lane, u32x4 p0, u32x4 p1) {
+    const int fr = lane & 15, fq = lane >> 4;
+    *(LAS u32x4*)(scr + fr * 144 + (F32 ? 32 * fq : 16 * fq)) = p0; *(LAS u32x4*)(scr + fr * 144 + (F32 ? 32 * fq + 16 : 64 + 16 * fq)) = p1;
+    const int ro = lane >> 3, pi = lane & 7;
+    const u32x4 a = *(const LAS u32x4*)(scr + ro * 144 + pi * 16), b = *(const LAS u32x4*)(scr + (8 + ro) * 144 + pi * 16);
+    *(u32x4*)(g0 + (size_t)ro * row_bytes + pi * 16) = a; *(u32x4*)(g0 + (size_t)(8 + ro) * row_bytes + pi * 16) = b;
+}
+struct RowLd { u32x4 a, b; };
+__device__ __forceinline__ RowLd rows_issue(const unsigned char* g0, size_t row_bytes, int lane) {
+    const int ro = lane >> 3, pi = lane & 7; RowLd r;
+    r.a = *(const u32x4*)(g0 + (size_t)ro * row_bytes + pi * 16); r.b = *(const u32x4*)(g0 + (size_t)(8 + ro) * row_bytes + pi * 16); return r;
+}
+template <bool F32 = false>
+__device__ __forceinline__ void rows_spread(LAS unsigned char* scr, int lane, const RowLd& r, u32x4& p0, u32x4& p1) {
+    const int fr = lane & 15, fq = lane >> 4, ro = lane >> 3, pi = lane & 7;
+    *(LAS u32x4*)(scr + ro * 144 + pi * 16) = r.a; *(LAS u32x4*)(scr + (8 + ro) * 144 + pi * 16) = r.b;
+    p0 = *(const LAS u32x4*)(scr + fr * 144 + (F32 ? 32 * fq : 16 * fq)); p1 = *(const LAS u32x4*)(scr + fr * 144 + (F32 ? 32 * fq + 16 : 64 + 16 * fq));
+}
 struct SchedInproj {
     int G, c;
     __device__ __forceinline__ bool next(int i, pg8::Unit& u) const {
-        const long L = (long)i * G + c; if (L >= 3712) return false;
-        if (L < 3584) { const int xcd = (int)(L & 7), off = (int)(L >> 3); u.pm = 8 * xcd + (off & 7); u.pn = off >> 3; }
-        else { const int q = (int)L - 3584; u.pm = 64 + (q & 7); u.pn = 16 + (q >> 3); }
+        const long L = (long)i * G + c; if (L >= 3456) return false;
+        if (L < 3328) { const int xcd = (int)(L & 7), off = (int)(L >> 3); u.pm = 8 * xcd + (off & 7); u.pn = 4 + (off >> 3); }
+        else { const int q = (int)L - 3328; u.pm = 64 + (q & 7); u.pn = 16 + (q >> 3); }
         u.x0 = 0; u.x1 = 0; u.nt = D / 64; u.keep = 0; u.aoff = (long)u.pm * 256 * D * 2; u.boff = (long)u.pn * 256 * D * 2; return true;
     }
 };
@@ -221,25 +240,25 @@
     __device__ __forceinline__ void operator()(f32x4 (&acc)[2][2][4][2], const pg8::Unit& u, int wr, int wc, int fr, int fq, LAS unsigned char* lds, int wid, int lane) const {
         const bool isctx = u.pm >= 64;
         const int blk = u.pn >> 3;
-        const int act = (blk == 0) ? ((u.pn >= 4) ? 1 : 0) : (blk == 1 || blk == 2) ? 3 : (blk == 3) ? 0 : (blk == 4) ? 1 : 2;
-        bf16_t* dst; int row0;
-        if (!isctx) { dst = (bf16_t*)(ws + (size_t)blk * 64 * MiB); row0 = u.pm * 256; }
+        const int act = (blk == 0) ? 1 : (blk == 1 || blk == 2) ? 3 : (blk == 3) ? 0 : (blk == 4) ? 1 : 2;
+        bf16_t* dst; int row0; int ldd = D;
+        if (!isctx) { dst = (bf16_t*)(ws + (size_t)blk * 64 * MiB); row0 = u.pm * 256; if (blk == 0) { dst = (bf16_t*)(ws + WS_ZFC); ldd = FW; } }
         else { dst = (bf16_t*)(ws + (blk == 2 ? WS_KC : WS_VC)); row0 = (u.pm - 64) * 256; }
-        const int colb = (u.pn & 7) * 256 + wc * 64 + 8 * fq;
+        const int colw = (blk == 0 ? (u.pn - 4) : (u.pn & 7)) * 256 + wc * 64;
         if (act != 3) {
 #pragma unroll
             for (int ai = 0; ai < 2; ++ai)
 #pragma unroll
                 for (int m = 0; m < 4; ++m) {
-                    bf16_t* rowp = dst + (size_t)(row0 + ai * 128 + wr * 64 + m * 16 + fr) * D + colb;
+                    u32x4 w[2];
 #pragma unroll
                     for (int bj = 0; bj < 2; ++bj) {
                         f32x4 v0 = acc[ai][bj][m][0], v1 = acc[ai][bj][m][1];
                         if (act == 1) { v0[0] = fast_silu(v0[0]); v0[1] = fast_silu(v0[1]); v0[2] = fast_silu(v0[2]); v0[3] = fast_silu(v0[3]); v1[0] = fast_silu(v1[0]); v1[1] = fast_silu(v1[1]); v1[2] = fast_silu(v1[2]); v1[3] = fast_silu(v1[3]); }
                         else if (act == 2) { v0[0] = fast_sigm(v0[0]); v0[1] = fast_sigm(v0[1]); v0[2] = fast_sigm(v0[2]); v0[3] = fast_sigm(v0[3]); v1[0] = fast_sigm(v1[0]); v1[1] = fast_sigm(v1[1]); v1[2] = fast_sigm(v1[2]); v1[3] = fast_sigm(v1[3]); }
-                        u32x4 w; w[0] = pg8::cvt_pk_bf16(v0[0], v0[1]); w[1] = pg8::cvt_pk_bf16(v0[2], v0[3]); w[2] = pg8::cvt_pk_bf16(v1[0], v1[1]); w[3] = pg8::cvt_pk_bf16(v1[2], v1[3]);
-                        __builtin_nontemporal_store(w, (u32x4*)(rowp + bj * 32));
+                        w[bj][0] = pg8::cvt_pk_bf16(v0[0], v0[1]); w[bj][1] = pg8::cvt_pk_bf16(v0[2], v0[3]); w[bj][2] = pg8::cvt_pk_bf16(v1[0], v1[1]); w[bj][3] = pg8::cvt_pk_bf16(v1[2], v1[3]);
                     }
+                    store_rows(lds + STG_OFF + wid * 2304, (unsigned char*)(dst + (size_t)(row0 + ai * 128 + wr * 64 + m * 16) * ldd + colw), (size_t)ldd * 2, lane, w[0], w[1]);
                 }
             return;
         }
@@ -285,37 +304,45 @@
                     y0b[3] = x0b[3] * c3[2] - x1b[3] * c3[3]; y1b[3] = x1b[3] * c3[2] + x0b[3] * c3[3];
                     x0a = y0a; x0b = y0b; x1a = y1a; x1b = y1b;
                 }
-                bf16_t* rowp = dst + (size_t)(row0 + ai * 128 + wr * 64 + m * 16 + fr) * D + colb;
                 u32x4 w0, w1;
                 w0[0] = pg8::cvt_pk_bf16(x0a[0], x0a[1]); w0[1] = pg8::cvt_pk_bf16(x0a[2], x0a[3]); w0[2] = pg8::cvt_pk_bf16(x0b[0], x0b[1]); w0[3] = pg8::cvt_pk_bf16(x0b[2], x0b[3]);
                 w1[0] = pg8::cvt_pk_bf16(x1a[0], x1a[1]); w1[1] = pg8::cvt_pk_bf16(x1a[2], x1a[3]); w1[2] = pg8::cvt_pk_bf16(x1b[0], x1b[1]); w1[3] = pg8::cvt_pk_bf16(x1b[2], x1b[3]);
-                __builtin_nontemporal_store(w0, (u32x4*)(rowp)); __builtin_nontemporal_store(w1, (u32x4*)(rowp + 32));
+                store_rows(lds + STG_OFF + wid * 2304, (unsigned char*)(dst + (size_t)(row0 + ai * 128 + wr * 64 + m * 16) * D + colw), (size_t)D * 2, lane, w0, w1);
             }
     }
 };
 
-struct SchedChan {
+struct SchedFold {
     int G, c;
     __device__ __forceinline__ bool next(int i, pg8::Unit& u) const {
-        const long L = (long)i * G + c; if (L >= 512) return false;
-        const int part = (int)(L & 1), g = (int)((L >> 1) & 3), pnt = (int)(L >> 3);
-        u.pm = part; u.pn = pnt; u.x0 = g; u.x1 = 0; u.nt = 4; u.keep = 0; u.aoff = (long)part * 256 * 256 * 2; u.boff = ((long)pnt * 256 * D + g * 256) * 2; return true;
-    }
-};
-struct EpiChan {
-    bf16_t* PQt;
-    __device__ __forceinline__ void operator()(f32x4 (&acc)[2][2][4][2], const pg8::Unit& u, int wr, int wc, int fr, int fq, LAS unsigned char*, int, int) const {
-        const int b = u.pn >> 3, n0 = (u.pn & 7) * 256, part = u.pm, g = u.x0;
-        bf16_t* base = PQt + ((size_t)(b * 1024 + g * 256) * 4096 + part * 2048 + n0 + wc * 64 + 8 * fq);
+        const long L = (long)i * G + c; if (L >= 64) return false;
+        const int part = (int)(L & 1), g = (int)((L >> 1) & 3), kt = (int)(L >> 3);
+        u.pm = part * 4 + g; u.pn = kt; u.x0 = 0; u.x1 = 0; u.nt = 4; u.keep = 0; u.aoff = (long)part * 256 * 256 * 2; u.boff = ((long)kt * 256 * FW + g * 256) * 2; return true;
+    }
+};
+struct SchedUft {
+    int G, c;
+    __device__ __forceinline__ bool next(int i, pg8::Unit& u) const {
+        const long L = (long)i * G + c; if (L >= 256) return false;
+        const int b = (int)(L >> 5), ct = (int)((L >> 3) & 3), tt = (int)(L & 7), part = tt >> 2;
+        u.pm = ct; u.pn = tt; u.x0 = b; u.x1 = 0; u.nt = D / 64; u.keep = 0;
+        u.aoff = (long)(part * 1024 + ct * 256) * D * 2; u.boff = ((long)b * 2048 + tt * 256) * D * 2; return true;
+    }
+};
+struct EpiTile {
+    bf16_t* base; long ld; int mode;
+    __device__ __forceinline__ void operator()(f32x4 (&acc)[2][2][4][2], const pg8::Unit& u, int wr, int wc, int fr, int fq, LAS unsigned char* lds, int wid, int lane) const {
+        const long row0 = (mode == 0) ? (long)u.pm * 256 : (long)u.x0 * 1024 + u.pm * 256;
+        bf16_t* p0 = base + (row0 + wr * 64) * ld + u.pn * 256 + wc * 64;
 #pragma unroll
         for (int ai = 0; ai < 2; ++ai)
 #pragma unroll
             for (int m = 0; m < 4; ++m) {
-                bf16_t* rowp = base + (size_t)(ai * 128 + wr * 64 + m * 16 + fr) * 4096;
+                u32x4 w[2];
 #pragma unroll
                 for (int bj = 0; bj < 2; ++bj) { const f32x4 v0 = acc[ai][bj][m][0], v1 = acc[ai][bj][m][1];
-                    u32x4 w; w[0] = pg8::cvt_pk_bf16(v0[0], v0[1]); w[1] = pg8::cvt_pk_bf16(v0[2], v0[3]); w[2] = pg8::cvt_pk_bf16(v1[0], v1[1]); w[3] = pg8::cvt_pk_bf16(v1[2], v1[3]);
-                    *(u32x4*)(rowp + bj * 32) = w; }
+                    w[bj][0] = pg8::cvt_pk_bf16(v0[0], v0[1]); w[bj][1] = pg8::cvt_pk_bf16(v0[2], v0[3]); w[bj][2] = pg8::cvt_pk_bf16(v1[0], v1[1]); w[bj][3] = pg8::cvt_pk_bf16(v1[2], v1[3]); }
+                store_rows(lds + STG_OFF + wid * 2304, (unsigned char*)(p0 + (long)(ai * 128 + m * 16) * ld), (size_t)ld * 2, lane, w[0], w[1]);
             }
     }
 };
@@ -324,27 +351,37 @@
     __device__ __forceinline__ bool next(int i, pg8::Unit& u) const {
         const long L = (long)i * G + c; if (L >= 256) return false;
         const int b = (int)(L >> 5), pm = (int)((L & 31) >> 2), pn = (int)(L & 3);
-        u.pm = pm; u.pn = pn; u.x0 = b; u.x1 = 0; u.nt = 64; u.keep = 0; u.aoff = (long)pm * 256 * 4096 * 2; u.boff = ((long)b * 1024 + pn * 256) * 4096 * 2; return true;
+        u.pm = pm; u.pn = pn; u.x0 = b; u.x1 = 0; u.nt = D / 64; u.keep = 0; u.aoff = (long)pm * 256 * D * 2; u.boff = ((long)b * 1024 + pn * 256) * D * 2; return true;
     }
 };
 __device__ __forceinline__ float bflo(unsigned w) { return __uint_as_float(w << 16); }
 __device__ __forceinline__ float bfhi(unsigned w) { return __uint_as_float(w & 0xffff0000u); }
 struct EpiPos {
-    bf16_t* UZ;
-    __device__ __forceinline__ void operator()(f32x4 (&acc)[2][2][4][2], const pg8::Unit& u, int wr, int wc, int fr, int fq, LAS unsigned char*, int, int) const {
-        bf16_t* base = UZ + ((size_t)(u.x0 * S + u.pm * 256) * D + OFF_ZF + u.pn * 256 + wc * 64 + 8 * fq);
-#pragma unroll
-        for (int ai = 0; ai < 2; ++ai)
-#pragma unroll
-            for (int m = 0; m < 4; ++m) {
-                bf16_t* rowp = base + (size_t)(ai * 128 + wr * 64 + m * 16 + fr) * D;
-#pragma unroll
-                for (int bj = 0; bj < 2; ++bj) { const f32x4 v0 = acc[ai][bj][m][0], v1 = acc[ai][bj][m][1];
-                    const u32x4 z = *(const u32x4*)(rowp + bj * 32);
-                    u32x4 w; w[0] = pg8::cvt_pk_bf16(v0[0] * bflo(z[0]), v0[1] * bfhi(z[0])); w[1] = pg8::cvt_pk_bf16(v0[2] * bflo(z[1]), v0[3] * bfhi(z[1]));
-                    w[2] = pg8::cvt_pk_bf16(v1[0] * bflo(z[2]), v1[1] * bfhi(z[2])); w[3] = pg8::cvt_pk_bf16(v1[2] * bflo(z[3]), v1[3] * bfhi(z[3]));
-                    *(u32x4*)(rowp + bj * 32) = w; }
-            }
+    const bf16_t* ZFC; bf16_t* MF; const float* PN;
+    __device__ __forceinline__ void operator()(f32x4 (&acc)[2][2][4][2], const pg8::Unit& u, int wr, int wc, int fr, int fq, LAS unsigned char* lds, int wid, int lane) const {
+        const int col = u.pn * 256 + wc * 64 + 8 * fq;
+        const float sg = (fr & 1) ? -0.022097086912079608f : 0.022097086912079608f;
+        const float* pn = PN + u.x0 * 1024 + col;
+        f32x4 pv[2][2];
+#pragma unroll
+        for (int bj = 0; bj < 2; ++bj) { pv[bj][0] = *(const f32x4*)(pn + bj * 32) * sg; pv[bj][1] = *(const f32x4*)(pn + bj * 32 + 4) * sg; }
+        LAS unsigned char* scr = lds + STG_OFF + wid * 2304;
+        const size_t rw = (size_t)u.x0 * S + u.pm * 256 + wr * 64; const int cw = u.pn * 256 + wc * 64;
+#define EPP_ROW(g) (rw + (size_t)(((g) >> 2) * 128 + ((g) & 3) * 16))
+        RowLd cur = rows_issue((const unsigned char*)(ZFC + EPP_ROW(0) * FW + cw), (size_t)FW * 2, lane), nx1 = rows_issue((const unsigned char*)(ZFC + EPP_ROW(1) * FW + cw), (size_t)FW * 2, lane);
+#pragma unroll
+        for (int g = 0; g < 8; ++g) {
+            RowLd nx2 = cur; if (g + 2 < 8) nx2 = rows_issue((const unsigned char*)(ZFC + EPP_ROW(g + 2) * FW + cw), (size_t)FW * 2, lane);
+            const int ai = g >> 2, m = g & 3;
+            u32x4 w[2], zz[2]; rows_spread(scr, lane, cur, zz[0], zz[1]);
+#pragma unroll
+            for (int bj = 0; bj < 2; ++bj) { const f32x4 v0 = acc[ai][bj][m][0] + pv[bj][0], v1 = acc[ai][bj][m][1] + pv[bj][1]; const u32x4 z = zz[bj];
+                w[bj][0] = pg8::cvt_pk_bf16(v0[0] * bflo(z[0]), v0[1] * bfhi(z[0])); w[bj][1] = pg8::cvt_pk_bf16(v0[2] * bflo(z[1]), v0[3] * bfhi(z[1]));
+                w[bj][2] = pg8::cvt_pk_bf16(v1[0] * bflo(z[2]), v1[1] * bfhi(z[2])); w[bj][3] = pg8::cvt_pk_bf16(v1[2] * bflo(z[3]), v1[3] * bfhi(z[3])); }
+            store_rows(scr, (unsigned char*)(MF + EPP_ROW(g) * D + cw), (size_t)D * 2, lane, w[0], w[1]);
+            cur = nx1; nx1 = nx2;
+        }
+#undef EPP_ROW
     }
 };
 struct SchedRows {
@@ -366,60 +403,70 @@
 };
 struct EpiY {
     bf16_t* SGF; const bf16_t* SGA;
-    __device__ __forceinline__ void mid(f32x4 (&acc)[2][2][4][2], const pg8::Unit& u, int wr, int wc, int fr, int fq) const {
-        const size_t base = (size_t)(u.pm * 256 + wr * 64 + fr) * D + u.pn * 256 + wc * 64 + 8 * fq;
-#pragma unroll
-        for (int ai = 0; ai < 2; ++ai)
-#pragma unroll
-            for (int m = 0; m < 4; ++m)
-#pragma unroll
-                for (int bj = 0; bj < 2; ++bj) {
-                    const size_t o = base + (size_t)(ai * 128 + m * 16) * D + bj * 32;
-                    const u32x4 gf = *(const u32x4*)(SGF + o), ga = *(const u32x4*)(SGA + o);
-                    f32x4& v0 = acc[ai][bj][m][0]; f32x4& v1 = acc[ai][bj][m][1];
-                    v0[0] *= bflo(gf[0]) * __builtin_amdgcn_rcpf(bflo(ga[0])); v0[1] *= bfhi(gf[0]) * __builtin_amdgcn_rcpf(bfhi(ga[0]));
-                    v0[2] *= bflo(gf[1]) * __builtin_amdgcn_rcpf(bflo(ga[1])); v0[3] *= bfhi(gf[1]) * __builtin_amdgcn_rcpf(bfhi(ga[1]));
-                    v1[0] *= bflo(gf[2]) * __builtin_amdgcn_rcpf(bflo(ga[2])); v1[1] *= bfhi(gf[2]) * __builtin_amdgcn_rcpf(bfhi(ga[2]));
-                    v1[2] *= bflo(gf[3]) * __builtin_amdgcn_rcpf(bflo(ga[3])); v1[3] *= bfhi(gf[3]) * __builtin_amdgcn_rcpf(bfhi(ga[3]));
-                    if (bj == 1) asm volatile("" ::: "memory");
-                }
-    }
-    __device__ __forceinline__ void operator()(f32x4 (&acc)[2][2][4][2], const pg8::Unit& u, int wr, int wc, int fr, int fq, LAS unsigned char*, int, int) const {
-        if (u.x0 == 0) { mid(acc, u, wr, wc, fr, fq); return; }
-        const size_t base = (size_t)(u.pm * 256 + wr * 64 + fr) * D + u.pn * 256 + wc * 64 + 8 * fq;
-#pragma unroll
-        for (int ai = 0; ai < 2; ++ai)
-#pragma unroll
-            for (int m = 0; m < 4; ++m)
-#pragma unroll
-                for (int bj = 0; bj < 2; ++bj) {
-                    const size_t o = base + (size_t)(ai * 128 + m * 16) * D + bj * 32;
-                    const u32x4 ga = *(const u32x4*)(SGA + o);
-                    const f32x4 v0 = acc[ai][bj][m][0], v1 = acc[ai][bj][m][1];
-                    u32x4 w; w[0] = pg8::cvt_pk_bf16(v0[0] * bflo(ga[0]), v0[1] * bfhi(ga[0])); w[1] = pg8::cvt_pk_bf16(v0[2] * bflo(ga[1]), v0[3] * bfhi(ga[1]));
-                    w[2] = pg8::cvt_pk_bf16(v1[0] * bflo(ga[2]), v1[1] * bfhi(ga[2])); w[3] = pg8::cvt_pk_bf16(v1[2] * bflo(ga[3]), v1[3] * bfhi(ga[3]));
-                    *(u32x4*)(SGF + o) = w;
-                }
+    __device__ __forceinline__ void mid(f32x4 (&acc)[2][2][4][2], const pg8::Unit& u, int wr, int wc, int fr, int fq, LAS unsigned char* lds, int wid, int lane) const {
+        LAS unsigned char* scr = lds + STG_OFF + wid * 2304;
+        const size_t o0 = (size_t)(u.pm * 256 + wr * 64) * D + u.pn * 256 + wc * 64;
+#define EPY_OFF(g) (o0 + (size_t)(((g) >> 2) * 128 + ((g) & 3) * 16) * D)
+        RowLd cf = rows_issue((const unsigned char*)(SGF + EPY_OFF(0)), (size_t)D * 2, lane), ca = rows_issue((const unsigned char*)(SGA + EPY_OFF(0)), (size_t)D * 2, lane);
+        RowLd nf = rows_issue((const unsigned char*)(SGF + EPY_OFF(1)), (size_t)D * 2, lane), na = rows_issue((const unsigned char*)(SGA + EPY_OFF(1)), (size_t)D * 2, lane);
+#pragma unroll
+        for (int g = 0; g < 8; ++g) {
+            RowLd n2f = cf, n2a = ca; if (g + 2 < 8) { n2f = rows_issue((const unsigned char*)(SGF + EPY_OFF(g + 2)), (size_t)D * 2, lane); n2a = rows_issue((const unsigned char*)(SGA + EPY_OFF(g + 2)), (size_t)D * 2, lane); }
+            const int ai = g >> 2, m = g & 3;
+            u32x4 gf[2], ga[2]; rows_spread(scr, lane, cf, gf[0], gf[1]); rows_spread(scr, lane, ca, ga[0], ga[1]);
+#pragma unroll
+            for (int bj = 0; bj < 2; ++bj) {
+                f32x4& v0 = acc[ai][bj][m][0]; f32x4& v1 = acc[ai][bj][m][1];
+                v0[0] *= bflo(gf[bj][0]) * __builtin_amdgcn_rcpf(bflo(ga[bj][0])); v0[1] *= bfhi(gf[bj][0]) * __builtin_amdgcn_rcpf(bfhi(ga[bj][0]));
+                v0[2] *= bflo(gf[bj][1]) * __builtin_amdgcn_rcpf(bflo(ga[bj][1])); v0[3] *= bfhi(gf[bj][1]) * __builtin_amdgcn_rcpf(bfhi(ga[bj][1]));
+                v1[0] *= bflo(gf[bj][2]) * __builtin_amdgcn_rcpf(bflo(ga[bj][2])); v1[1] *= bfhi(gf[bj][2]) * __builtin_amdgcn_rcpf(bfhi(ga[bj][2]));
+                v1[2] *= bflo(gf[bj][3]) * __builtin_amdgcn_rcpf(bflo(ga[bj][3])); v1[3] *= bfhi(gf[bj][3]) * __builtin_amdgcn_rcpf(bfhi(ga[bj][3]));
+            }
+            cf = nf; ca = na; nf = n2f; na = n2a;
+        }
+    }
+    __device__ __forceinline__ void operator()(f32x4 (&acc)[2][2][4][2], const pg8::Unit& u, int wr, int wc, int fr, int fq, LAS unsigned char* lds, int wid, int lane) const {
+        if (u.x0 == 0) { mid(acc, u, wr, wc, fr, fq, lds, wid, lane); return; }
+        LAS unsigned char* scr = lds + STG_OFF + wid * 2304;
+        const size_t o0 = (size_t)(u.pm * 256 + wr * 64) * D + u.pn * 256 + wc * 64;
+        RowLd cur = rows_issue((const unsigned char*)(SGA + EPY_OFF(0)), (size_t)D * 2, lane), nx1 = rows_issue((const unsigned char*)(SGA + EPY_OFF(1)), (size_t)D * 2, lane);
+#pragma unroll
+        for (int g = 0; g < 8; ++g) {
+            RowLd nx2 = cur; if (g + 2 < 8) nx2 = rows_issue((const unsigned char*)(SGA + EPY_OFF(g + 2)), (size_t)D * 2, lane);
+            const int ai = g >> 2, m = g & 3;
+            u32x4 w[2], gg[2]; rows_spread(scr, lane, cur, gg[0], gg[1]);
+#pragma unroll
+            for (int bj = 0; bj < 2; ++bj) { const u32x4 ga = gg[bj]; const f32x4 v0 = acc[ai][bj][m][0], v1 = acc[ai][bj][m][1];
+                w[bj][0] = pg8::cvt_pk_bf16(v0[0] * bflo(ga[0]), v0[1] * bfhi(ga[0])); w[bj][1] = pg8::cvt_pk_bf16(v0[2] * bflo(ga[1]), v0[3] * bfhi(ga[1]));
+                w[bj][2] = pg8::cvt_pk_bf16(v1[0] * bflo(ga[2]), v1[1] * bfhi(ga[2])); w[bj][3] = pg8::cvt_pk_bf16(v1[2] * bflo(ga[3]), v1[3] * bfhi(ga[3])); }
+            store_rows(scr, (unsigned char*)(SGF + EPY_OFF(g)), (size_t)D * 2, lane, w[0], w[1]);
+            cur = nx1; nx1 = nx2;
+        }
+#undef EPY_OFF
     }
 };
 struct EpiOut {
     const float* x; const float* mod; float* out;
-    __device__ __forceinline__ void operator()(f32x4 (&acc)[2][2][4][2], const pg8::Unit& u, int wr, int wc, int fr, int fq, LAS unsigned char*, int, int) const {
+    __device__ __forceinline__ void operator()(f32x4 (&acc)[2][2][4][2], const pg8::Unit& u, int wr, int wc, int fr, int fq, LAS unsigned char* lds, int wid, int lane) const {
         const int col = u.pn * 256 + wc * 64 + 8 * fq;
         const float* gate = mod + (size_t)(u.pm >> 3) * 3 * D + 2 * D + col;
         f32x4 gt[2][2];
 #pragma unroll
         for (int bj = 0; bj < 2; ++bj) { gt[bj][0] = *(const f32x4*)(gate + bj * 32); gt[bj][1] = *(const f32x4*)(gate + bj * 32 + 4); }
-#pragma unroll
-        for (int ai = 0; ai < 2; ++ai)
-#pragma unroll
-            for (int m = 0; m < 4; ++m) {
-                const size_t o = (size_t)(u.pm * 256 + ai * 128 + wr * 64 + m * 16 + fr) * D + col;
-#pragma unroll
-                for (int bj = 0; bj < 2; ++bj)
-#pragma unroll
-                    for (int n = 0; n < 2; ++n) { const f32x4 xv = __builtin_nontemporal_load((const f32x4*)(x + o + bj * 32 + n * 4)); __builtin_nontemporal_store(xv + gt[bj][n] * acc[ai][bj][m][n], (f32x4*)(out + o + bj * 32 + n * 4)); }
-            }
+        LAS unsigned char* scr = lds + STG_OFF + wid * 2304;
+        const size_t o0 = (size_t)(u.pm * 256 + wr * 64) * D + u.pn * 256 + wc * 64;
+#define EPO_OFF(g) (o0 + (size_t)((((g) >> 3) & 1) * 128 + (((g) >> 1) & 3) * 16) * D + ((g) & 1) * 32)
+        RowLd cur = rows_issue((const unsigned char*)(x + EPO_OFF(0)), (size_t)D * 4, lane), nx1 = rows_issue((const unsigned char*)(x + EPO_OFF(1)), (size_t)D * 4, lane);
+#pragma unroll
+        for (int g = 0; g < 16; ++g) {
+            RowLd nx2 = cur; if (g + 2 < 16) nx2 = rows_issue((const unsigned char*)(x + EPO_OFF(g + 2)), (size_t)D * 4, lane);
+            const int ai = (g >> 3) & 1, m = (g >> 1) & 3, bj = g & 1;
+            u32x4 x0, x1; rows_spread<true>(scr, lane, cur, x0, x1);
+            const f32x4 r0 = __builtin_bit_cast(f32x4, x0) + gt[bj][0] * acc[ai][bj][m][0], r1 = __builtin_bit_cast(f32x4, x1) + gt[bj][1] * acc[ai][bj][m][1];
+            store_rows<true>(scr, (unsigned char*)(out + EPO_OFF(g)), (size_t)D * 4, lane, __builtin_bit_cast(u32x4, r0), __builtin_bit_cast(u32x4, r1));
+            cur = nx1; nx1 = nx2;
+        }
+#undef EPO_OFF
     }
 };
 
@@ -428,124 +475,159 @@
 __device__ __forceinline__ v4i16_t vtr(const LAS unsigned char* p) { return __builtin_amdgcn_ds_read_tr16_b64_v4i16((LAS v4i16_t*)p); }
 struct Tensors { const bf16_t* Q; bf16_t* O; const bf16_t* K; const bf16_t* V; const bf16_t* KC; const bf16_t* VC; const bf16_t* SZA; const float* rpb; const float* shift; };
 
-__device__ __forceinline__ void pair(const LAS unsigned char* Kb, const LAS unsigned char* Vb, int keybase, const bf16x8 (&qf)[4], f32x4 (&o)[8], float& lsum,
-                                     int fr, int fq, bool local, const int (&dcv)[2][4], const LAS float* Trow, float shift) {
-    f32x4 sx = (f32x4){0.f, 0.f, 0.f, 0.f}, sy = (f32x4){0.f, 0.f, 0.f, 0.f};
-    const int krow = keybase + fr;
-#pragma unroll
-    for (int ks = 0; ks < 4; ++ks) {
-        const int pos = ((4 * ks + fq) ^ (krow & 15)) * 16;
-        const bf16x8 kx = *(const LAS bf16x8*)(Kb + krow * 256 + pos), ky = *(const LAS bf16x8*)(Kb + (krow + 16) * 256 + pos);
-        sx = __builtin_amdgcn_mfma_f32_16x16x32_bf16(kx, qf[ks], sx, 0, 0, 0);
-        sy = __builtin_amdgcn_mfma_f32_16x16x32_bf16(ky, qf[ks], sy, 0, 0, 0);
-    }
+__device__ __forceinline__ bf16x8 softmax_pack(const f32x4& sx, const f32x4& sy, float& lsum, bool local, const int (&dcv)[2][4], const LAS float* Trow, float shift) {
     float px[4], py[4];
 #pragma unroll
     for (int j = 0; j < 4; ++j) {
         if (local) {
             const int ix = dcv[0][j], iy = dcv[1][j];
             const float bx = Trow[ix < 0 ? 0 : ix], by = Trow[iy < 0 ? 0 : iy];
-            px[j] = ix < 0 ? 0.f : __builtin_amdgcn_exp2f(sx[j] + bx - shift);
-            py[j] = iy < 0 ? 0.f : __builtin_amdgcn_exp2f(sy[j] + by - shift);
-        } else { px[j] = __builtin_amdgcn_exp2f(sx[j] - shift); py[j] = __builtin_amdgcn_exp2f(sy[j] - shift); }
+            px[j] = ix < 0 ? 0.f : __builtin_amdgcn_exp2f(sx[j] + bx);
+            py[j] = iy < 0 ? 0.f : __builtin_amdgcn_exp2f(sy[j] + by);
+        } else { px[j] = __builtin_amdgcn_exp2f(sx[j]); py[j] = __builtin_amdgcn_exp2f(sy[j]); }
     }
     lsum += ((px[0] + px[1]) + (px[2] + px[3])) + ((py[0] + py[1]) + (py[2] + py[3]));
     u32x4 pw; pw[0] = pg8::cvt_pk_bf16(px[0], px[1]); pw[1] = pg8::cvt_pk_bf16(px[2], px[3]); pw[2] = pg8::cvt_pk_bf16(py[0], py[1]); pw[3] = pg8::cvt_pk_bf16(py[2], py[3]);
-    const bf16x8 pb = __builtin_bit_cast(bf16x8, pw);
-    const int vrow = keybase + 4 * fq + (fr >> 2), sw = (vrow & 7) << 1;
-    const LAS unsigned char* vp = Vb + vrow * 256 + (fr & 1) * 8;
-    const int ch = (fr & 3) >> 1;
-#pragma unroll
-    for (int db = 0; db < 8; ++db) {
-        const int pos = ((2 * db + ch) ^ sw) * 16;
-        const v4i16_t vx = vtr(vp + pos), vy = vtr(vp + 16 * 256 + pos);
-        const bf16x8 vf = (bf16x8){vx[0], vx[1], vx[2], vx[3], vy[0], vy[1], vy[2], vy[3]};
-        o[db] = __builtin_amdgcn_mfma_f32_16x16x32_bf16(vf, pb, o[db], 0, 0, 0);
+    return __builtin_bit_cast(bf16x8, pw);
+}
+__device__ __forceinline__ void glds16(const void* gsrc, unsigned lds_dst) { unsigned keep;
+    asm volatile("s_mov_b32 %0, m0\n\ts_mov_b32 m0, %2\n\ts_nop 0\n\tglobal_load_lds_dwordx4 %1, off\n\ts_mov_b32 m0, %0" : "=&s"(keep) : "v"(gsrc), "s"(lds_dst) : "memory"); }
+#define NATT_R128(dst, addr, off) asm volatile("ds_read_b128 %0, %1 offset:%2" : "=v"(dst) : "v"(addr), "i"(off))
+#define NATT_TR64(dst, addr, off) asm volatile("ds_read_b64_tr_b16 %0, %1 offset:%2" : "=v"(dst) : "v"(addr), "i"(off))
+#define NATT_WAIT(n) do { __builtin_amdgcn_sched_barrier(0); asm volatile("s_waitcnt lgkmcnt(" #n ")" ::: "memory"); __builtin_amdgcn_sched_barrier(0); } while (0)
+#define NATT_VF(x, y) (bf16x8){x[0], x[1], x[2], x[3], y[0], y[1], y[2], y[3]}
+template <bool LOCAL>
+__device__ __forceinline__ void step2(unsigned Kb, unsigned Vb, int kbA, int kbB, const bf16x8 (&qA)[4], const bf16x8 (&qB)[4], f32x4 (&oA)[8], f32x4 (&oB)[8],
+                                      float& lA, float& lB, int fr, int fq, const int (&dcvA)[2][4], const int (&dcvB)[2][4], const LAS float* Trow, float shift) {
+    asm volatile("" : "+v"(fr), "+v"(fq));
+    const int krA = kbA + fr, krB = kbB + fr, ch = (fr & 3) >> 1;
+    const int vrA = kbA + 4 * fq + (fr >> 2), swA = (vrA & 7) << 1, vrB = kbB + 4 * fq + (fr >> 2), swB = (vrB & 7) << 1;
+    const unsigned vaA = Vb + vrA * 256 + (fr & 1) * 8, vaB = Vb + vrB * 256 + (fr & 1) * 8;
+    bf16x8 kxA[4], kyA[4], kxB[4], kyB[4];
+#pragma unroll
+    for (int ks = 0; ks < 4; ++ks) { const unsigned a = Kb + krA * 256 + (((4 * ks + fq) ^ (krA & 15)) << 4); NATT_R128(kxA[ks], a, 0); NATT_R128(kyA[ks], a, 4096); }
+    if (LOCAL) {
+#pragma unroll
+        for (int ks = 0; ks < 4; ++ks) { const unsigned a = Kb + krB * 256 + (((4 * ks + fq) ^ (krB & 15)) << 4); NATT_R128(kxB[ks], a, 0); NATT_R128(kyB[ks], a, 4096); }
+    }
+    v4i16_t x0[4], y0[4], x1[4], y1[4];
+#pragma unroll
+    for (int d = 0; d < 4; ++d) { const unsigned a = vaA + (((2 * d + ch) ^ swA) << 4); NATT_TR64(x0[d], a, 0); NATT_TR64(y0[d], a, 4096); }
+    NATT_WAIT(8);
+    f32x4 sxA = (f32x4){-shift, -shift, -shift, -shift}, syA = sxA, sxB = sxA, syB = sxA;
+#pragma unroll
+    for (int ks = 0; ks < 4; ++ks) {
+        sxA = __builtin_amdgcn_mfma_f32_16x16x32_bf16(kxA[ks], qA[ks], sxA, 0, 0, 0);
+        syA = __builtin_amdgcn_mfma_f32_16x16x32_bf16(kyA[ks], qA[ks], syA, 0, 0, 0);
+        sxB = __builtin_amdgcn_mfma_f32_16x16x32_bf16(LOCAL ? kxB[ks] : kxA[ks], qB[ks], sxB, 0, 0, 0);
+        syB = __builtin_amdgcn_mfma_f32_16x16x32_bf16(LOCAL ? kyB[ks] : kyA[ks], qB[ks], syB, 0, 0, 0);
+    }
+    const bf16x8 pbA = softmax_pack(sxA, syA, lA, LOCAL, dcvA, Trow, shift);
+    const bf16x8 pbB = softmax_pack(sxB, syB, lB, LOCAL, dcvB, Trow, shift);
+    NATT_WAIT(0);
+#pragma unroll
+    for (int d = 0; d < 4; ++d) { const unsigned a = vaA + (((2 * (d + 4) + ch) ^ swA) << 4); NATT_TR64(x1[d], a, 0); NATT_TR64(y1[d], a, 4096); }
+    __builtin_amdgcn_sched_barrier(0);
+#pragma unroll
+    for (int d = 0; d < 4; ++d) { const bf16x8 vf = NATT_VF(x0[d], y0[d]); oA[d] = __builtin_amdgcn_mfma_f32_16x16x32_bf16(vf, pbA, oA[d], 0, 0, 0); if (!LOCAL) oB[d] = __builtin_amdgcn_mfma_f32_16x16x32_bf16(vf, pbB, oB[d], 0, 0, 0); }
+    NATT_WAIT(0);
+    if (LOCAL) {
+#pragma unroll
+        for (int d = 0; d < 4; ++d) { const unsigned a = vaB + (((2 * d + ch) ^ swB) << 4); NATT_TR64(x0[d], a, 0); NATT_TR64(y0[d], a, 4096); }
+        __builtin_amdgcn_sched_barrier(0);
+    }
+#pragma unroll
+    for (int d = 0; d < 4; ++d) { const bf16x8 vf = NATT_VF(x1[d], y1[d]); oA[d + 4] = __builtin_amdgcn_mfma_f32_16x16x32_bf16(vf, pbA, oA[d + 4], 0, 0, 0); if (!LOCAL) oB[d + 4] = __builtin_amdgcn_mfma_f32_16x16x32_bf16(vf, pbB, oB[d + 4], 0, 0, 0); }
+    if (LOCAL) {
+        NATT_WAIT(0);
+#pragma unroll
+        for (int d = 0; d < 4; ++d) { const unsigned a = vaB + (((2 * (d + 4) + ch) ^ swB) << 4); NATT_TR64(x1[d], a, 0); NATT_TR64(y1[d], a, 4096); }
+        __builtin_amdgcn_sched_barrier(0);
+#pragma unroll
+        for (int d = 0; d < 4; ++d) { const bf16x8 vf = NATT_VF(x0[d], y0[d]); oB[d] = __builtin_amdgcn_mfma_f32_16x16x32_bf16(vf, pbB, oB[d], 0, 0, 0); }
+        NATT_WAIT(0);
+#pragma unroll
+        for (int d = 0; d < 4; ++d) { const bf16x8 vf = NATT_VF(x1[d], y1[d]); oB[d + 4] = __builtin_amdgcn_mfma_f32_16x16x32_bf16(vf, pbB, oB[d + 4], 0, 0, 0); }
     }
 }
 
 __device__ __forceinline__ void attn_phase(LAS unsigned char* lds, const Tensors& T, int vcu) {
     int tid = threadIdx.x; asm volatile("" : "+v"(tid));
     const int lane = tid & 63, wid = __builtin_amdgcn_readfirstlane(tid >> 6), fr = lane & 15, fq = lane >> 4;
-    const int bh = vcu >> 1, b = bh >> 4, h = bh & 15;
+    const unsigned lds0 = (unsigned)(size_t)lds;
     LAS float* Tb = (LAS float*)(lds + XCH_OFF);
-    for (int i = tid; i < 465; i += NWAVES * 64) Tb[i] = T.rpb[h * 465 + i] * 1.4426950408889634f;
-    const float shift = T.shift[0];
-    const int s = wid & 3, wq = wid >> 2;
-    const int cw = (s == 0) ? 0 : (s == 1) ? 8 : (s == 2) ? 24 : 32;
-    const int c = 16 * s + fr, cst = min(max(c - 8, 0), 48);
-    int dcv[2][4];
-#pragma unroll
-    for (int blk = 0; blk < 2; ++blk)
-#pragma unroll
-        for (int j = 0; j < 4; ++j) { const int kc = cw + 16 * blk + 4 * fq + j; dcv[blk][j] = (kc >= cst && kc < cst + 16) ? (kc - c + 15) : -1; }
+    float shift = T.shift[0]; asm volatile("" : "+v"(shift));
+    const int sA = 2 * (wid & 1), sB = sA + 1, wq = wid >> 1;
+    const int cwA = (sA == 0) ? 0 : 24, cwB = (sB == 1) ? 8 : 32;
+    int dcvA[2][4], dcvB[2][4];
+    {   const int cA = 16 * sA + fr, cstA = min(max(cA - 8, 0), 48), cB = 16 * sB + fr, cstB = min(max(cB - 8, 0), 48);
+#pragma unroll
+        for (int blk = 0; blk < 2; ++blk)
+#pragma unroll
+            for (int j = 0; j < 4; ++j) { const int kcA = cwA + 16 * blk + 4 * fq + j, kcB = cwB + 16 * blk + 4 * fq + j;
+                dcvA[blk][j] = (kcA >= cstA && kcA < cstA + 16) ? (kcA - cA + 15) : -1; dcvB[blk][j] = (kcB >= cstB && kcB < cstB + 16) ? (kcB - cB + 15) : -1; } }
     const bool isV = wid >= 4;
-    const int drow = 16 * (wid & 3) + (lane >> 4), dp = lane & 15;
-    for (int ui = 0; ui < 8; ++ui) {
-        const int rp = (vcu & 1) * 8 + ui, r0 = 2 * rp, qrow = r0 + wq;
-        const int rs0 = min(max(r0 - 4, 0), 24), rs1 = min(max(r0 - 3, 0), 24), rsq = wq ? rs1 : rs0;
-        const int ntile = 4 + (rs1 + 8 - rs0);
-        const size_t qtok = (size_t)b * S + qrow * 64 + 16 * s + fr;
+    const int drow = 32 * (wid & 3) + (lane >> 4), dp = lane & 15;
+    for (int ui = 0; ui < 4; ++ui) {
+        const int bh = (vcu >> 5) * 16 + ((vcu >> 3) & 3) * 4 + ui, b = bh >> 4, h = bh & 15;
+        for (int i = tid; i < 465; i += NWAVES * 64) Tb[i] = T.rpb[h * 465 + i] * 1.4426950408889634f;
+        const int rq = (vcu + 2 * ui) & 7, r0 = 4 * rq, qrow = r0 + wq;
+        const int rsu = min(max(r0 - 4, 0), 24), nl = min(max(r0 - 1, 0), 24) + 8 - rsu, rsq = min(max(qrow - 4, 0), 24);
+        const int ntile = 2 + ((nl + 1) >> 1);
+        const size_t qtok = (size_t)b * S + qrow * 64 + 16 * sA + fr;
         const bf16_t* qp = T.Q + qtok * D + h * HD; bf16_t* op = T.O + qtok * D + h * HD;
-        bf16x8 qf[4];
-#pragma unroll
-        for (int ks = 0; ks < 4; ++ks) qf[ks] = *(const bf16x8*)(qp + 32 * ks + 8 * fq);
-        f32x4 o[8];
-#pragma unroll
-        for (int db = 0; db < 8; ++db) o[db] = (f32x4){0.f, 0.f, 0.f, 0.f};
-        float lsum = 0.f;
-#define NATT_ISSUE(j) do { const int j_ = (j); const bf16_t* src_; \
-            if (j_ < 4) src_ = (isV ? T.VC : T.KC) + ((size_t)b * L + 64 * j_) * D + h * HD; \
-            else src_ = (isV ? T.V : T.K) + ((size_t)b * S + (rs0 + j_ - 4) * 64) * D + h * HD; \
-            LAS unsigned char* dst_ = lds + (j_ & 1) * 32768 + (isV ? 16384 : 0) + (wid & 3) * 4096; \
-            _Pragma("unroll") for (int e_ = 0; e_ < 4; ++e_) { const int row_ = drow + 4 * e_; const int c_ = isV ? (dp ^ ((row_ & 7) << 1)) : (dp ^ (row_ & 15)); \
-                __builtin_amdgcn_global_load_lds((const unsigned*)(src_ + (size_t)row_ * D + c_ * 8), (LAS unsigned*)(dst_ + e_ * 1024), 16, 0, 0); } } while (0)
+        bf16x8 qA[4], qB[4];
+#pragma unroll
+        for (int ks = 0; ks < 4; ++ks) { qA[ks] = *(const bf16x8*)(qp + 32 * ks + 8 * fq); qB[ks] = *(const bf16x8*)(qp + (size_t)16 * D + 32 * ks + 8 * fq); }
+        f32x4 oA[8], oB[8];
+#pragma unroll
+        for (int db = 0; db < 8; ++db) { oA[db] = (f32x4){0.f, 0.f, 0.f, 0.f}; oB[db] = (f32x4){0.f, 0.f, 0.f, 0.f}; }
+        float lA = 0.f, lB = 0.f;
+        asm volatile("" : "+v"(qA[0]), "+v"(qA[1]), "+v"(qA[2]), "+v"(qA[3]), "+v"(qB[0]), "+v"(qB[1]), "+v"(qB[2]), "+v"(qB[3]));
+#define NATT_ISSUE(j) do { const int j_ = (j); const bf16_t* src_; bool go_ = true; \
+            if (j_ < 2) src_ = (isV ? T.VC : T.KC) + ((size_t)b * L + 128 * j_) * D + h * HD; \
+            else { src_ = (isV ? T.V : T.K) + ((size_t)b * S + (rsu + 2 * (j_ - 2)) * 64) * D + h * HD; go_ = ((wid & 3) < 2) || (2 * (j_ - 2) + 1 < nl); } \
+            if (go_) { int drow_ = drow, dp_ = dp; asm volatile("" : "+v"(drow_), "+v"(dp_)); \
+            const unsigned dst_ = (unsigned)__builtin_amdgcn_readfirstlane(lds0 + (j_ & 1) * 65536 + (isV ? 32768 : 0) + (wid & 3) * 8192); \
+            _Pragma("unroll") for (int e_ = 0; e_ < 8; ++e_) { const int row_ = drow_ + 4 * e_; const int c_ = isV ? (dp_ ^ ((row_ & 7) << 1)) : (dp_ ^ (row_ & 15)); \
+                glds16(src_ + (size_t)row_ * D + c_ * 8, dst_ + e_ * 1024); } } } while (0)
+#define NATT_TILE_SYNC() do { asm volatile("s_waitcnt vmcnt(0) lgkmcnt(0)\n\ts_barrier" ::: "memory"); __builtin_amdgcn_sched_barrier(0); } while (0)
         NATT_ISSUE(0);
-        for (int j = 0; j < ntile; ++j) {
-            asm volatile("s_waitcnt vmcnt(0) lgkmcnt(0)" ::: "memory"); __builtin_amdgcn_s_barrier(); asm volatile("" ::: "memory");
+#pragma unroll 1
+        for (int j = 0; j < 2; ++j) {
+            NATT_TILE_SYNC();
+            NATT_ISSUE(j + 1);
+            const unsigned Kb = lds0 + (j & 1) * 65536, Vb = Kb + 32768;
+#pragma unroll 1
+            for (int pr = 0; pr < 4; ++pr) step2<false>(Kb, Vb, 32 * pr, 32 * pr, qA, qB, oA, oB, lA, lB, fr, fq, dcvA, dcvB, Tb, shift);
+        }
+#pragma unroll 1
+        for (int j = 2; j < ntile; ++j) {
+            NATT_TILE_SYNC();
             if (j + 1 < ntile) NATT_ISSUE(j + 1);
-            const LAS unsigned char* Kb = lds + (j & 1) * 32768; const LAS unsigned char* Vb = Kb + 16384;
-            if (j < 4) {
-                pair(Kb, Vb, 0, qf, o, lsum, fr, fq, false, dcv, Tb, shift);
-                pair(Kb, Vb, 32, qf, o, lsum, fr, fq, false, dcv, Tb, shift);
-            } else {
-                const int kr = rs0 + j - 4;
-                if (kr >= rsq && kr < rsq + 8) pair(Kb, Vb, cw, qf, o, lsum, fr, fq, true, dcv, Tb + (kr - qrow + 7) * 31, shift);
+            const unsigned Kb = lds0 + (j & 1) * 65536, Vb = Kb + 32768;
+#pragma unroll 1
+            for (int hr = 0; hr < 2; ++hr) {
+                const int kr = rsu + 2 * (j - 2) + hr;
+                if (kr >= rsq && kr < rsq + 8) step2<true>(Kb, Vb, 64 * hr + cwA, 64 * hr + cwB, qA, qB, oA, oB, lA, lB, fr, fq, dcvA, dcvB, Tb + (kr - qrow + 7) * 31, shift);
             }
         }
 #undef NATT_ISSUE
-        asm volatile("s_waitcnt lgkmcnt(0)" ::: "memory"); __builtin_amdgcn_s_barrier(); asm volatile("" ::: "memory");
-        lsum += __shfl_xor(lsum, 16); lsum += __shfl_xor(lsum, 32);
-        const float inv = 1.0f / lsum;
+        asm volatile("s_waitcnt lgkmcnt(0)\n\ts_barrier" ::: "memory"); __builtin_amdgcn_sched_barrier(0);
+        lA += __shfl_xor(lA, 16); lA += __shfl_xor(lA, 32); lB += __shfl_xor(lB, 16); lB += __shfl_xor(lB, 32);
+        const float invA = 1.0f / lA, invB = 1.0f / lB;
         const bf16_t* zp = T.SZA + qtok * D + h * HD + 4 * fq;
 #pragma unroll
         for (int db = 0; db < 8; ++db) {
-            const u32x2 z = *(const u32x2*)(zp + 16 * db);
-            u32x2 w; w[0] = pg8::cvt_pk_bf16(o[db][0] * inv * bflo(z[0]), o[db][1] * inv * bfhi(z[0])); w[1] = pg8::cvt_pk_bf16(o[db][2] * inv * bflo(z[1]), o[db][3] * inv * bfhi(z[1]));
+            const u32x2 zA = *(const u32x2*)(zp + 16 * db), zB = *(const u32x2*)(zp + (size_t)16 * D + 16 * db);
+            u32x2 w; w[0] = pg8::cvt_pk_bf16(oA[db][0] * invA * bflo(zA[0]), oA[db][1] * invA * bfhi(zA[0])); w[1] = pg8::cvt_pk_bf16(oA[db][2] * invA * bflo(zA[1]), oA[db][3] * invA * bfhi(zA[1]));
             *(u32x2*)(op + 16 * db + 4 * fq) = w;
-        }
-    }
-}
-}
-
-#ifndef REP_P0
-#define REP_P0 1
-#endif
-#ifndef REP_P1
-#define REP_P1 1
-#endif
-#ifndef REP_P2
-#define REP_P2 1
-#endif
-#ifndef REP_P3C
-#define REP_P3C 1
-#endif
-#ifndef REP_ATT
-#define REP_ATT 1
-#endif
-#ifndef REP_P6
-#define REP_P6 1
-#endif
+            w[0] = pg8::cvt_pk_bf16(oB[db][0] * invB * bflo(zB[0]), oB[db][1] * invB * bfhi(zB[0])); w[1] = pg8::cvt_pk_bf16(oB[db][2] * invB * bflo(zB[1]), oB[db][3] * invB * bfhi(zB[1]));
+            *(u32x2*)(op + (size_t)16 * D + 16 * db + 4 * fq) = w;
+        }
+    }
+}
+}
 
 struct MArgs { const float* in[13]; float* out; unsigned char* ws; int ph_lo, ph_hi, li, pad; };
 struct Frame {
@@ -566,6 +648,29 @@
         bf16_t* dst = WT + (size_t)(n0 + 4 * lane + j) * ldo + koff + k0;
         *(u32x4*)dst = a; *(u32x4*)(dst + 8) = b;
     }
+}
+struct CopyItem { const float* W; bf16_t* WT; int N, ldo, koff, k0, n0; };
+__device__ __forceinline__ void p0_copy_load(const CopyItem& c, int wave, int lane, f32x4 (&v)[8][2]) {
+    const float* src = c.W + (size_t)(c.k0 + 8 * wave) * c.N + c.n0 + 4 * lane;
+#pragma unroll
+    for (int r = 0; r < 8; ++r) { v[r][0] = __builtin_nontemporal_load((const f32x4*)(src + (size_t)r * c.N)); v[r][1] = __builtin_nontemporal_load((const f32x4*)(src + (size_t)r * c.N + 256)); }
+}
+__device__ __forceinline__ void p0_copy_finish(const CopyItem& c, LAS unsigned char* T, int wave, int lane, const f32x4 (&v)[8][2]) {
+#pragma unroll
+    for (int i = 0; i < 2; ++i)
+#pragma unroll
+        for (int j = 0; j < 4; ++j) {
+            u32x4 a; a[0] = pk2(v[0][i][j], v[1][i][j]); a[1] = pk2(v[2][i][j], v[3][i][j]); a[2] = pk2(v[4][i][j], v[5][i][j]); a[3] = pk2(v[6][i][j], v[7][i][j]);
+            *(LAS u32x4*)(T + (256 * i + 4 * lane + j) * 144 + wave * 16) = a;
+        }
+    __syncthreads();
+#pragma unroll
+    for (int e = 0; e < 8; ++e) {
+        const int n = wave * 64 + 8 * e + (lane >> 3), p = lane & 7;
+        const u32x4 w = *(const LAS u32x4*)(T + n * 144 + p * 16);
+        *(u32x4*)(c.WT + (size_t)(c.n0 + n) * c.ldo + c.koff + c.k0 + 8 * p) = w;
+    }
+    __syncthreads();
 }
 __device__ __forceinline__ void p0_mod_item(const float* c, const float* cctx, const float* wmod, const float* bmod, float* mod, LAS unsigned char* lds, int item, int wave, int lane) {
     LAS float* scr = (LAS float*)(lds + wave * 16384);
@@ -612,21 +717,29 @@
             for (int q = 0; q < 4; ++q) { float v[2];
 #pragma unroll
                 for (int z = 0; z < 2; ++z) { const int e = e0 + 2 * q + z, part = e >> 16, cp = (e >> 8) & 255, cc = e & 255, mm = (cp * cc) & 255;
-                    const float rev = (float)mm * (1.0f / 256.0f); v[z] = (part == 0 ? __builtin_amdgcn_cosf(rev) : __builtin_amdgcn_sinf(rev)) * 0.0625f; }
+                    const float rev = (float)mm * (1.0f / 256.0f); v[z] = (part == 0 ? __builtin_amdgcn_cosf(rev) : -__builtin_amdgcn_sinf(rev)) * 0.0625f; }
                 w[q] = pk2(v[0], v[1]); }
             *(u32x4*)(CS + e0) = (u32x4){w[0], w[1], w[2], w[3]}; }
     } else {
         const int k1 = item - 33;
 #pragma unroll
-        for (int i = 0; i < 8; ++i) { const int kk0 = (i * 64 + lane) * 8; unsigned w[4];
+        for (int i = 0; i < 4; ++i) { const int kk0 = (i * 64 + lane) * 8; unsigned w[4];
 #pragma unroll
             for (int q = 0; q < 4; ++q) { float v[2];
 #pragma unroll
-                for (int z = 0; z < 2; ++z) { const int kk = kk0 + 2 * q + z, part = kk >> 11, n = kk & 2047, mm = (k1 * n) & 2047;
-                    const float rev = (float)mm * (1.0f / 2048.0f); v[z] = (part == 0 ? __builtin_amdgcn_cosf(rev) : -__builtin_amdgcn_sinf(rev)) * 0.022097086912079608f; }
+                for (int z = 0; z < 2; ++z) { const int kk = kk0 + 2 * q + z, part = kk >> 10, n = kk & 1023, mm = (k1 * n) & 2047;
+                    const float rev = (float)mm * (1.0f / 2048.0f); v[z] = (part == 0 ? __builtin_amdgcn_cosf(rev) : __builtin_amdgcn_sinf(rev)) * 0.022097086912079608f; }
                 w[q] = pk2(v[0], v[1]); }
-            *(u32x4*)(DFTA + (size_t)k1 * 4096 + kk0) = (u32x4){w[0], w[1], w[2], w[3]}; }
-    }
+            *(u32x4*)(DFTA + (size_t)k1 * 2048 + kk0) = (u32x4){w[0], w[1], w[2], w[3]}; }
+    }
+}
+__device__ __forceinline__ void p0_wuf_row(const float* win, bf16_t* Wuf, int k, int lane) {
+    const float* src = win + (size_t)k * INW + lane * 16;
+    const f32x4 a = *(const f32x4*)(src), b = *(const f32x4*)(src + 4), c = *(const f32x4*)(src + 8), d = *(const f32x4*)(src + 12);
+    u32x4 w0, w1; w0[0] = pk2(a[0], a[1]); w0[1] = pk2(a[2], a[3]); w0[2] = pk2(b[0], b[1]); w0[3] = pk2(b[2], b[3]);
+    w1[0] = pk2(c[0], c[1]); w1[1] = pk2(c[2], c[3]); w1[2] = pk2(d[0], d[1]); w1[3] = pk2(d[2], d[3]);
+    bf16_t* dst = Wuf + (size_t)k * FW + lane * 16;
+    *(u32x4*)dst = w0; *(u32x4*)(dst + 8) = w1;
 }
 __device__ __forceinline__ void p1_hnorm_row(const float* src, const float* shift, const float* scale, bf16_t* dst, int lane) {
     f32x4 v[8]; float ss = 0.f;
@@ -642,6 +755,51 @@
         o[0] = pk2(v[j][0] * rstd * (1.f + sc[0]) + sh[0], v[j][1] * rstd * (1.f + sc[1]) + sh[1]);
         o[1] = pk2(v[j][2] * rstd * (1.f + sc[2]) + sh[2], v[j][3] * rstd * (1.f + sc[3]) + sh[3]);
         *(u32x2*)(dst + k) = o;
+    }
+}
+__device__ __forceinline__ void p1_pair_load(const float* xb, int n, int lane, f32x4 (&a)[8], f32x4 (&b)[8]) {
+    const int n2 = (n == 0) ? 1024 : 2048 - n;
+    const float* s0 = xb + (size_t)n * D; const float* s1 = xb + (size_t)n2 * D;
+#pragma unroll
+    for (int j = 0; j < 8; ++j) { a[j] = __builtin_nontemporal_load((const f32x4*)(s0 + (j * 64 + lane) * 4)); b[j] = __builtin_nontemporal_load((const f32x4*)(s1 + (j * 64 + lane) * 4)); }
+}
+__device__ __forceinline__ void p1_pair_finish(const f32x4 (&a)[8], const f32x4 (&b)[8], const float* shift, const float* scale, bf16_t* Hb, bf16_t* HEb, int n, int lane) {
+    const int n2 = (n == 0) ? 1024 : 2048 - n;
+    float sa = 0.f, sb = 0.f;
+#pragma unroll
+    for (int j = 0; j < 8; ++j) { sa += (a[j][0] * a[j][0] + a[j][1] * a[j][1]) + (a[j][2] * a[j][2] + a[j][3] * a[j][3]); sb += (b[j][0] * b[j][0] + b[j][1] * b[j][1]) + (b[j][2] * b[j][2] + b[j][3] * b[j][3]); }
+    sa = wave_sum(sa); sb = wave_sum(sb);
+    const float ra = 1.0f / sqrtf(sa * (1.0f / D) + 1e-6f), rb = 1.0f / sqrtf(sb * (1.0f / D) + 1e-6f);
+#pragma unroll
+    for (int j = 0; j < 8; ++j) {
+        const int k = (j * 64 + lane) * 4;
+        const f32x4 sc = *(const f32x4*)(scale + k), sh = *(const f32x4*)(shift + k);
+        const f32x4 ha = a[j] * ra * (sc + 1.f) + sh, hb = b[j] * rb * (sc + 1.f) + sh;
+        u32x2 o; o[0] = pk2(ha[0], ha[1]); o[1] = pk2(ha[2], ha[3]); *(u32x2*)(Hb + (size_t)n * D + k) = o;
+        o[0] = pk2(hb[0], hb[1]); o[1] = pk2(hb[2], hb[3]); *(u32x2*)(Hb + (size_t)n2 * D + k) = o;
+        f32x4 he, ho;
+        if (n == 0) { he = ha; ho = (f32x4){0.f, 0.f, 0.f, 0.f}; } else { he = ha + hb; ho = ha - hb; }
+        o[0] = pk2(he[0], he[1]); o[1] = pk2(he[2], he[3]); *(u32x2*)(HEb + (size_t)n * D + k) = o;
+        o[0] = pk2(ho[0], ho[1]); o[1] = pk2(ho[2], ho[3]); *(u32x2*)(HEb + (size_t)(1024 + n) * D + k) = o;
+    }
+}
+__device__ __forceinline__ void p3_pn_item(const bf16_t* H, const bf16_t* WPQ, float* PN, int item, int lane) {
+    const int ch0 = item * 2;
+    u32x4 w[2][4];
+#pragma unroll
+    for (int c = 0; c < 2; ++c)
+#pragma unroll
+        for (int q = 0; q < 4; ++q) w[c][q] = *(const u32x4*)(WPQ + (size_t)(ch0 + c) * D + (q * 64 + lane) * 8);
+#pragma unroll 1
+    for (int b = 0; b < NB; ++b) {
+        const bf16_t* hr = H + ((size_t)b * S + 1024) * D;
+        float a0 = 0.f, a1 = 0.f;
+#pragma unroll
+        for (int q = 0; q < 4; ++q) { const u32x4 hv = *(const u32x4*)(hr + (q * 64 + lane) * 8);
+#pragma unroll
+            for (int e = 0; e < 4; ++e) { a0 += bflo(hv[e]) * bflo(w[0][q][e]) + bfhi(hv[e]) * bfhi(w[0][q][e]); a1 += bflo(hv[e]) * bflo(w[1][q][e]) + bfhi(hv[e]) * bfhi(w[1][q][e]); } }
+        a0 = wave_sum(a0); a1 = wave_sum(a1);
+        if (lane < 2) PN[b * 1024 + ch0 + lane] = lane ? a1 : a0;
     }
 }
 
@@ -660,8 +818,9 @@
     float* shiftp = (float*)(ws + WS_ROPE + 65536);
     const float* wf = args.in[10]; const float* wa = args.in[11]; const float* wo = args.in[12];
     bf16_t* Wfa_t = (bf16_t*)(ws + WS_WFA); bf16_t* Wo_t = (bf16_t*)(ws + WS_WO); bf16_t* DFTA = (bf16_t*)(ws + WS_DFTA); bf16_t* CS = (bf16_t*)(ws + WS_CS);
+    bf16_t* WPQ = (bf16_t*)(ws + WS_WPQ); bf16_t* HEO = (bf16_t*)(ws + WS_HEO); bf16_t* PQT = (bf16_t*)(ws + WS_PQT); float* PN = (float*)(ws + WS_PN);
     float* mod = (float*)(ws + WS_MOD); float2* rope = (float2*)(ws + WS_ROPE);
-    bf16_t* H = (bf16_t*)(dob + DO_H); bf16_t* Win_t = (bf16_t*)(dob + DO_WIN);
+    bf16_t* H = (bf16_t*)(dob + DO_H); bf16_t* Win_t = (bf16_t*)(dob + DO_WIN); bf16_t* Wuf = (bf16_t*)(dob + DO_WUF);
     for (int u = F.tid; u < (LDS_BYTES - LDSCTL_OFF) / 4; u += NWAVES * 64) ((LAS unsigned*)(F.lds + LDSCTL_OFF))[u] = 0u;
     __syncthreads();
     XcdBarrier bar = xcd_barrier_post(F.ctl + CW_BAR + args.li * XCD_BAR_WORDS, F.MISC + 8);
@@ -669,29 +828,57 @@
 #define IN(k) (lo <= (k) && (k) < hi)
 #define BOTH(k) (IN(k) && IN((k) + 1))
 
-    for (int rep = 0; rep < REP_P0; ++rep) if (IN(0)) {
+    if (IN(0)) {
         for (int it = F.vcu; it < 384; it += F.G) p0_mod_item(c, cctx, wmod, bmod, mod, F.lds, it, F.wave, F.lane);
-        for (int it = F.wave * F.G + F.vcu; it < 33 + 2048; it += F.G * NWAVES) p0_table_item(rope, CS, DFTA, qg, kg, rpb, shiftp, it, F.lane);
-        {   constexpr int I_WIN = 16 * 56, I_WO = 16 * 8, I_WA = 16 * 8, I_WF = 8 * 8;
-            for (int wi = F.vcu; wi < I_WIN + I_WO + I_WA + I_WF; wi += F.G) {
-                int r = wi;
-                if (r < I_WIN) { const int kb = r & 15, nb = r >> 4; p0_transpose_item(win, INW, Win_t, D, 0, kb * 128 + F.wave * 16, nb * 256, F.lane); continue; } r -= I_WIN;
-                if (r < I_WO) { const int kb = r & 15, nb = r >> 4; p0_transpose_item(wo, D, Wo_t, D, 0, kb * 128 + F.wave * 16, nb * 256, F.lane); continue; } r -= I_WO;
-                if (r < I_WA) { const int kb = r & 15, nb = r >> 4; p0_transpose_item(wa, D, Wfa_t, 3072, 1024, kb * 128 + F.wave * 16, nb * 256, F.lane); continue; } r -= I_WA;
-                { const int kb = r & 7, nb = r >> 3; p0_transpose_item(wf, D, Wfa_t, 3072, 0, kb * 128 + F.wave * 16, nb * 256, F.lane); }
+        for (int it = F.wave * F.G + F.vcu; it < 33 + 2048 + 2048; it += F.G * NWAVES) {
+            if (it < 33 + 2048) p0_table_item(rope, CS, DFTA, qg, kg, rpb, shiftp, it, F.lane); else p0_wuf_row(win, Wuf, it - (33 + 2048), F.lane); }
+        {   constexpr int I_WIN = 32 * 26, I_WO = 32 * 4, I_WA = 32 * 4, I_WF = 16 * 4, NIT = I_WIN + I_WO + I_WA + I_WF;
+            auto item = [&](int wi) { CopyItem ci; int r = wi;
+                if (r < I_WIN) { ci = CopyItem{win, Win_t, INW, D, 0, (r & 31) * 64, 1024 + (r >> 5) * 512}; return ci; } r -= I_WIN;
+                if (r < I_WO) { ci = CopyItem{wo, Wo_t, D, D, 0, (r & 31) * 64, (r >> 5) * 512}; return ci; } r -= I_WO;
+                if (r < I_WA) { ci = CopyItem{wa, Wfa_t, D, 3072, 1024, (r & 31) * 64, (r >> 5) * 512}; return ci; } r -= I_WA;
+                ci = CopyItem{wf, Wfa_t, D, 3072, 0, (r & 15) * 64, (r >> 4) * 512}; return ci; };
+            f32x4 va[8][2], vb[8][2];
+            int wi = F.vcu;
+            if (wi < NIT) p0_copy_load(item(wi), F.wave, F.lane, va);
+#pragma unroll 1
+            for (; wi < NIT; wi += F.G) {
+                const int wn = wi + F.G;
+                if (wn < NIT) p0_copy_load(item(wn), F.wave, F.lane, vb);
+                p0_copy_finish(item(wi), F.lds, F.wave, F.lane, va);
+#pragma unroll
+                for (int r = 0; r < 8; ++r) { va[r][0] = vb[r][0]; va[r][1] = vb[r][1]; }
             } }
         if (BOTH(0)) xcd_barrier(bar);
     }
-    for (int rep = 0; rep < REP_P1; ++rep) if (IN(1)) {
+    if (IN(1)) {
+        {   pg8::Gemm g{CS, Wuf, 256, FW};
+            SchedFold Sc{F.G, F.vcu};
+            EpiTile E{WPQ, (long)D, 0};
+            pg8::gemm_phase<EpiTile, SchedFold>(F.lds, g, Sc, E); }
         const int gw = F.vcu * NWAVES + F.wave, NGW = F.G * NWAVES;
-        for (int row = gw; row < NB * S + NB * L; row += NGW) {
-            const float* src; int mb;
-            if (row < NB * S) { src = x + (size_t)row * D; mb = row / S; } else { src = ctx + (size_t)(row - NB * S) * D; mb = 8; }
-            p1_hnorm_row(src, mod + (size_t)mb * 3 * D, mod + (size_t)mb * 3 * D + D, H + (size_t)row * D, F.lane);
-        }
+        {   f32x4 ra[8], rb[8], na[8], nb[8];
+            int it = gw;
+            if (it < NB * 1024) p1_pair_load(x + (size_t)(it >> 10) * S * D, it & 1023, F.lane, ra, rb);
+#pragma unroll 1
+            for (; it < NB * 1024; it += NGW) {
+                const int itn = it + NGW, b = it >> 10, n = it & 1023;
+                if (itn < NB * 1024) p1_pair_load(x + (size_t)(itn >> 10) * S * D, itn & 1023, F.lane, na, nb);
+                p1_pair_finish(ra, rb, mod + (size_t)b * 3 * D, mod + (size_t)b * 3 * D + D, H + (size_t)b * S * D, HEO + (size_t)b * S * D, n, F.lane);
+#pragma unroll
+                for (int j = 0; j < 8; ++j) { ra[j] = na[j]; rb[j] = nb[j]; }
+            } }
+        for (int r2 = gw; r2 < NB * L; r2 += NGW) p1_hnorm_row(ctx + (size_t)r2 * D, mod + (size_t)8 * 3 * D, mod + (size_t)8 * 3 * D + D, H + (size_t)(NB * S + r2) * D, F.lane);
         if (BOTH(1)) xcd_barrier(bar);
     }
-    for (int rep = 0; rep < REP_P2; ++rep) if (IN(2)) {
+    if (IN(2)) {
+        {
+            pg8::Gemm g{WPQ, HEO, D, D};
+            SchedUft Sc{F.G, F.vcu};
+            EpiTile E{PQT, (long)D, 1};
+            pg8::gemm_phase<EpiTile, SchedUft>(F.lds, g, Sc, E);
+            xcd_barrier(bar);
+        }
         pg8::Gemm g{H, Win_t, D, D};
         SchedInproj Sc{F.G, (int)blockIdx.x};
         EpiInproj E{ws, qg, kg, rope};
@@ -699,30 +886,26 @@
         if (BOTH(2)) xcd_barrier(bar);
     }
     if (IN(3)) {
-        pg8::Gemm g{CS, (const bf16_t*)(ws + WS_UZ), 256, D};
-        SchedChan Sc{F.G, (int)blockIdx.x};
-        EpiChan E{(bf16_t*)(dob + DO_PQT)};
-        for (int rep = 0; rep < REP_P3C; ++rep) pg8::gemm_phase<EpiChan, SchedChan>(F.lds, g, Sc, E);
+        for (int it = F.wave * F.G + F.vcu; it < 512; it += F.G * NWAVES) p3_pn_item(H, WPQ, PN, it, F.lane);
         natt::Tensors AT{(const bf16_t*)(ws + WS_Q), (bf16_t*)(ws + WS_Q), (const bf16_t*)(ws + WS_K), (const bf16_t*)(ws + WS_V), (const bf16_t*)(ws + WS_KC), (const bf16_t*)(ws + WS_VC), (const bf16_t*)(ws + WS_SZA), rpb, shiftp};
-        for (int rep = 1; rep < REP_ATT; ++rep) { natt::Tensors AD = AT; AD.O = (bf16_t*)(dob + 64 * MiB); natt::attn_phase(F.lds, AD, F.vcu); }
         natt::attn_phase(F.lds, AT, F.vcu);
         if (BOTH(3)) xcd_barrier(bar);
     }
     if (IN(4)) {
-        pg8::Gemm g{DFTA, (const bf16_t*)(dob + DO_PQT), 4096, 4096};
+        pg8::Gemm g{DFTA, PQT, D, D};
         SchedPos Sc{F.G, F.vcu};
-        EpiPos E{(bf16_t*)(ws + WS_UZ)};
+        EpiPos E{(const bf16_t*)(ws + WS_ZFC), (bf16_t*)(ws + WS_SZA), PN};
         pg8::gemm_phase<EpiPos, SchedPos>(F.lds, g, Sc, E);
         if (BOTH(4)) xcd_barrier(bar);
     }
     if (IN(5)) {
-        pg8::Gemm g{(const bf16_t*)(ws + WS_UZ) + OFF_ZF, Wfa_t, D, 3072};
-        SchedY Sc{F.G, (int)blockIdx.x, (long)(WS_Q - WS_UZ) - (long)OFF_ZF * 2};
+        pg8::Gemm g{(const bf16_t*)(ws + WS_SZA), Wfa_t, D, 3072};
+        SchedY Sc{F.G, (int)blockIdx.x, (long)WS_Q - (long)WS_SZA};
         EpiY E{(bf16_t*)(ws + WS_SGF), (const bf16_t*)(ws + WS_SGA)};
         pg8::gemm_phase<EpiY, SchedY>(F.lds, g, Sc, E);
         if (BOTH(5)) xcd_barrier(bar);
     }
-    for (int rep = 0; rep < REP_P6; ++rep) if (IN(6)) {
+    if (IN(6)) {
         pg8::Gemm g{(const bf16_t*)(ws + WS_SGF), Wo_t, D, D};
         SchedRows Sc{F.G, (int)blockIdx.x};
         EpiOut E{x, mod, args.out};
@@ -748,6 +931,7 @@
     (void)hipMemsetAsync(ws + WS_CTL, 0, 1 * MiB, stream);
     MArgs a; memset(&a, 0, sizeof(a));
     for (int i = 0; i < 13; ++i) a.in[i] = (const float*)d_in[i];
-    a.out = (float*)d_out; a.ws = ws; a.ph_lo = 0; a.ph_hi = 7; a.li = 0;
+    a.out = (float*)d_out; a.ws = ws;
+    a.ph_lo = 0; a.ph_hi = 7; a.li = 0;
     hipLaunchKernelGGL(mega_fwd, dim3(grid), dim3(NWAVES * 64), LDS_BYTES, stream, a);
 }
```

Result: faster. 1.511 ms (-16.4%).
